# Kernel optimization log

Measured on AMD Instinct MI355X. Metric: run time of the kernel, lower is better.

## Reference

```python
"""Hybrid streaming encoder trunk: one inference step for two request groups that share weights.

Each of DEPTH layers is
  h  = RMSNorm(x)
  P  = h @ w_in                                  one combined input projection, columns partitioned:
       [conv x_in | conv B | conv C | rwkv r | rwkv k | rwkv v | decay lora-in | icl-rate lora-in |
        gate lora-in | branch gate (conv) | branch gate (rwkv)]
  conv branch  (LFM2 short conv): u = C * x_in ; y_c = (B * causal_depthwise_conv3(u)) @ w_out_conv
  rwkv branch  (RWKV-7 time mixing): token shift on projected columns, data-dependent decay,
       in-context learning rate a, generalized delta-rule matrix state per head,
       per-head GroupNorm + bonus term, sigmoid low-rank output gate; y_r = (...) @ w_out_rwkv
  x  = x + (sigmoid(gate_c) * y_c + sigmoid(gate_r) * y_r) @ w_o
  x  = x + relu(RMSNorm(x) @ w_up)^2 @ w_down
followed by one final RMSNorm.

Inputs:
  x_prompt   (BATCH, SEQ, D_MODEL)          first chunks of new streams (no history)
  x_sample   (DEC_BATCH, DEC_SEQ, D_MODEL)  next frames of running streams
  cache_conv (DEPTH, DEC_BATCH, CONV_WIDTH-1, D_CONV)   last 2 conv input rows (u = C * x_in)
  state_shift(DEPTH, DEC_BATCH, D_MODEL)                last normalised mixer input row h (token shift)
  state_wkv  (DEPTH, DEC_BATCH, N_RWKV_HEADS, HEAD_DIM, HEAD_DIM)  RWKV-7 state S[value, key]
  followed by the per-layer weights (leading DEPTH axis) and the final norm gain.

Returns the tuple
  (y_prompt        (BATCH, SEQ, D_MODEL),
   y_sample        (DEC_BATCH, DEC_SEQ, D_MODEL),
   new_conv_prompt (DEPTH, BATCH, CONV_WIDTH-1, D_CONV),
   new_shift_prompt(DEPTH, BATCH, D_MODEL),
   new_wkv_prompt  (DEPTH, BATCH, N_RWKV_HEADS, HEAD_DIM, HEAD_DIM),
   new_conv_sample (DEPTH, DEC_BATCH, CONV_WIDTH-1, D_CONV),
   new_shift_sample(DEPTH, DEC_BATCH, D_MODEL),
   new_wkv_sample  (DEPTH, DEC_BATCH, N_RWKV_HEADS, HEAD_DIM, HEAD_DIM))
"""
import math
import jax
import jax.numpy as jnp
from jax import lax

D_MODEL = 2048
BATCH = 4
SEQ = 4096
DEPTH = 4
DEC_BATCH = 16
DEC_SEQ = 64

D_CONV = D_MODEL // 2
D_RWKV = D_MODEL // 2
HEAD_DIM = 64
N_RWKV_HEADS = D_RWKV // HEAD_DIM
CONV_WIDTH = 3
DECAY_LORA = 64
AAA_LORA = 64
GATE_LORA = 128
D_FF = 4 * D_MODEL
RMS_EPS = 1e-6
GN_EPS = 64e-5
DECAY_SCALE = math.exp(-0.5)

OFF_CIN = 0
OFF_CB = OFF_CIN + D_CONV
OFF_CC = OFF_CB + D_CONV
OFF_R = OFF_CC + D_CONV
OFF_K = OFF_R + D_RWKV
OFF_V = OFF_K + D_RWKV
OFF_WL = OFF_V + D_RWKV
OFF_AL = OFF_WL + DECAY_LORA
OFF_GL = OFF_AL + AAA_LORA
OFF_GATE_CONV = OFF_GL + GATE_LORA
OFF_GATE_RWKV = OFF_GATE_CONV + D_MODEL
D_IN = OFF_GATE_RWKV + D_MODEL
D_SHIFT = OFF_GATE_CONV - OFF_R


def rmsnorm(x, g):
    xf = x.astype(jnp.float32)
    out = xf * lax.rsqrt(jnp.mean(xf * xf, axis=-1, keepdims=True) + RMS_EPS) * g.astype(jnp.float32)
    return out.astype(x.dtype)


def wkv_scan(S0, r, w, k, kk, a, v):
    """RWKV-7 per-token recurrence. Inputs (B,T,H,N) float32, S0 (B,H,N,N) [value,key].
    S_t = S_{t-1} diag(w_t) - (S_{t-1} kk_t)(a_t*kk_t)^T + v_t k_t^T ;  y_t = S_t r_t"""
    xs = tuple(jnp.moveaxis(t, 1, 0) for t in (r, w, k, kk, a, v))

    def step(S, inp):
        r_t, w_t, k_t, kk_t, a_t, v_t = inp
        sa = jnp.einsum('bhvk,bhk->bhv', S, kk_t)
        S = (S * w_t[:, :, None, :]
             - sa[..., None] * (kk_t * a_t)[:, :, None, :]
             + v_t[..., None] * k_t[:, :, None, :])
        y = jnp.einsum('bhvk,bhk->bhv', S, r_t)
        return S, y

    S_final, ys = lax.scan(step, S0, xs)
    return jnp.moveaxis(ys, 0, 1), S_final


def layer(x, conv_state, shift_state, wkv_state,
          norm1, w_in, mu_shift, conv_w, w0, w2, a0, a2, g2, k_k, k_a, r_k,
          ln_x_w, ln_x_b, w_out_conv, w_out_rwkv, w_o, norm2, w_up, w_down):
    Bsz, T, _ = x.shape
    h = rmsnorm(x, norm1)
    P = h @ w_in

    c_in = P[..., OFF_CIN:OFF_CB]
    c_b = P[..., OFF_CB:OFF_CC]
    c_c = P[..., OFF_CC:OFF_R]
    u = c_c * c_in
    u_pad = jnp.concatenate([conv_state.astype(u.dtype), u], axis=1)
    conv = sum(conv_w[j] * u_pad[:, j:j + T] for j in range(CONV_WIDTH))
    y_conv = (c_b * conv) @ w_out_conv
    new_conv = u_pad[:, T:]

    p_cur = P[..., OFF_R:OFF_GATE_CONV]
    p_first = shift_state.astype(h.dtype)[:, None, :] @ w_in[:, OFF_R:OFF_GATE_CONV]
    p_prev = jnp.concatenate([p_first, p_cur[:, :-1]], axis=1)
    p_mix = p_cur + mu_shift * (p_prev - p_cur)
    new_shift = h[:, -1]

    r = p_mix[..., OFF_R - OFF_R:OFF_K - OFF_R]
    k = p_mix[..., OFF_K - OFF_R:OFF_V - OFF_R]
    v = p_mix[..., OFF_V - OFF_R:OFF_WL - OFF_R]
    xw = p_mix[..., OFF_WL - OFF_R:OFF_AL - OFF_R]
    xa = p_mix[..., OFF_AL - OFF_R:OFF_GL - OFF_R]
    xg = p_mix[..., OFF_GL - OFF_R:]

    d = (w0 + jnp.tanh(xw) @ w2).astype(jnp.float32)
    w = jnp.exp(-DECAY_SCALE * jax.nn.sigmoid(d))
    a = jax.nn.sigmoid((a0 + xa @ a2).astype(jnp.float32))
    g = jax.nn.sigmoid(xg) @ g2

    heads = lambda t: t.astype(jnp.float32).reshape(Bsz, T, N_RWKV_HEADS, HEAD_DIM)
    rf, kf, vf, wf, af = heads(r), heads(k), heads(v), heads(w), heads(a)
    k_k_h = k_k.astype(jnp.float32).reshape(N_RWKV_HEADS, HEAD_DIM)
    k_a_h = k_a.astype(jnp.float32).reshape(N_RWKV_HEADS, HEAD_DIM)
    kk = kf * k_k_h
    kk = kk / jnp.maximum(jnp.sqrt(jnp.sum(kk * kk, axis=-1, keepdims=True)), 1e-12)
    kf = kf * (1.0 + (af - 1.0) * k_a_h)

    y, S_new = wkv_scan(wkv_state.astype(jnp.float32), rf, wf, kf, kk, af, vf)
    mean = jnp.mean(y, axis=-1, keepdims=True)
    var = jnp.mean(jnp.square(y - mean), axis=-1, keepdims=True)
    yn = ((y - mean) * lax.rsqrt(var + GN_EPS)).reshape(Bsz, T, D_RWKV)
    yn = yn * ln_x_w.astype(jnp.float32) + ln_x_b.astype(jnp.float32)
    bonus = jnp.sum(rf * kf * r_k.astype(jnp.float32), axis=-1, keepdims=True) * vf
    y_r = (yn + bonus.reshape(Bsz, T, D_RWKV)).astype(x.dtype) * g
    y_rwkv = y_r @ w_out_rwkv

    gate_c = jax.nn.sigmoid(P[..., OFF_GATE_CONV:OFF_GATE_RWKV])
    gate_r = jax.nn.sigmoid(P[..., OFF_GATE_RWKV:])
    x = x + (gate_c * y_conv + gate_r * y_rwkv) @ w_o

    h2 = rmsnorm(x, norm2)
    x = x + jnp.square(jax.nn.relu(h2 @ w_up)) @ w_down
    return x, new_conv, new_shift, S_new.astype(wkv_state.dtype)


def trunk(x, conv_states, shift_states, wkv_states,
          norm1, w_in, mu_shift, conv_w, w0, w2, a0, a2, g2, k_k, k_a, r_k,
          ln_x_w, ln_x_b, w_out_conv, w_out_rwkv, w_o, norm2, w_up, w_down, norm_f):
    convs, shifts, wkvs = [], [], []
    for l in range(DEPTH):
        x, c, s, S = layer(x, conv_states[l], shift_states[l], wkv_states[l],
                           norm1[l], w_in[l], mu_shift[l], conv_w[l], w0[l], w2[l], a0[l], a2[l],
                           g2[l], k_k[l], k_a[l], r_k[l], ln_x_w[l], ln_x_b[l], w_out_conv[l],
                           w_out_rwkv[l], w_o[l], norm2[l], w_up[l], w_down[l])
        convs.append(c)
        shifts.append(s)
        wkvs.append(S)
    return rmsnorm(x, norm_f), jnp.stack(convs), jnp.stack(shifts), jnp.stack(wkvs)


def setup_inputs(seed: int = 0) -> dict:
    key = jax.random.key(seed)
    ks = jax.random.split(key, 32)
    nrm = lambda k, shape, s: s * jax.random.normal(k, shape, jnp.float32)
    L = DEPTH
    return {
        "x_prompt": nrm(ks[0], (BATCH, SEQ, D_MODEL), 1.0),
        "x_sample": nrm(ks[1], (DEC_BATCH, DEC_SEQ, D_MODEL), 1.0),
        "cache_conv": nrm(ks[2], (L, DEC_BATCH, CONV_WIDTH - 1, D_CONV), 1.0),
        "state_shift": nrm(ks[3], (L, DEC_BATCH, D_MODEL), 1.0),
        "state_wkv": nrm(ks[4], (L, DEC_BATCH, N_RWKV_HEADS, HEAD_DIM, HEAD_DIM), 0.5),
        "norm1": 1.0 + nrm(ks[5], (L, D_MODEL), 0.02),
        "w_in": nrm(ks[6], (L, D_MODEL, D_IN), D_MODEL ** -0.5),
        "mu_shift": jax.random.uniform(ks[7], (L, D_SHIFT), jnp.float32),
        "conv_w": nrm(ks[8], (L, CONV_WIDTH, D_CONV), CONV_WIDTH ** -0.5),
        "w0": nrm(ks[9], (L, D_RWKV), 0.5),
        "w2": nrm(ks[10], (L, DECAY_LORA, D_RWKV), DECAY_LORA ** -0.5),
        "a0": nrm(ks[11], (L, D_RWKV), 0.1),
        "a2": nrm(ks[12], (L, AAA_LORA, D_RWKV), AAA_LORA ** -0.5),
        "g2": nrm(ks[13], (L, GATE_LORA, D_RWKV), GATE_LORA ** -0.5),
        "k_k": 0.85 + nrm(ks[14], (L, D_RWKV), 0.02),
        "k_a": 1.0 + nrm(ks[15], (L, D_RWKV), 0.02),
        "r_k": nrm(ks[16], (L, N_RWKV_HEADS, HEAD_DIM), 0.1),
        "ln_x_w": 1.0 + nrm(ks[17], (L, D_RWKV), 0.02),
        "ln_x_b": nrm(ks[18], (L, D_RWKV), 0.02),
        "w_out_conv": nrm(ks[19], (L, D_CONV, D_MODEL), D_CONV ** -0.5),
        "w_out_rwkv": nrm(ks[20], (L, D_RWKV, D_MODEL), D_RWKV ** -0.5),
        "w_o": nrm(ks[21], (L, D_MODEL, D_MODEL), D_MODEL ** -0.5),
        "norm2": 1.0 + nrm(ks[22], (L, D_MODEL), 0.02),
        "w_up": nrm(ks[23], (L, D_MODEL, D_FF), D_MODEL ** -0.5),
        "w_down": nrm(ks[24], (L, D_FF, D_MODEL), D_FF ** -0.5),
        "norm_f": 1.0 + nrm(ks[25], (D_MODEL,), 0.02),
    }


def reference(x_prompt, x_sample, cache_conv, state_shift, state_wkv,
              norm1, w_in, mu_shift, conv_w, w0, w2, a0, a2, g2, k_k, k_a, r_k,
              ln_x_w, ln_x_b, w_out_conv, w_out_rwkv, w_o, norm2, w_up, w_down, norm_f):
    dt = x_prompt.dtype
    zero_conv = jnp.zeros((DEPTH, BATCH, CONV_WIDTH - 1, D_CONV), dt)
    zero_shift = jnp.zeros((DEPTH, BATCH, D_MODEL), dt)
    zero_wkv = jnp.zeros((DEPTH, BATCH, N_RWKV_HEADS, HEAD_DIM, HEAD_DIM), state_wkv.dtype)
    y_prompt, conv_p, shift_p, wkv_p = trunk(
        x_prompt, zero_conv, zero_shift, zero_wkv,
        norm1, w_in, mu_shift, conv_w, w0, w2, a0, a2, g2, k_k, k_a, r_k,
        ln_x_w, ln_x_b, w_out_conv, w_out_rwkv, w_o, norm2, w_up, w_down, norm_f)
    y_sample, conv_s, shift_s, wkv_s = trunk(
        x_sample, cache_conv, state_shift, state_wkv,
        norm1, w_in, mu_shift, conv_w, w0, w2, a0, a2, g2, k_k, k_a, r_k,
        ln_x_w, ln_x_b, w_out_conv, w_out_rwkv, w_o, norm2, w_up, w_down, norm_f)
    return (y_prompt, y_sample, conv_p, shift_p, wkv_p, conv_s, shift_s, wkv_s)
```

## Files before the change

kernel.hip:

```cpp
#include <hip/hip_runtime.h>
#include <cstdio>
#include <cstdint>

#ifndef MK_ONE_LAUNCH
#define MK_ONE_LAUNCH 1
#endif

__device__ __forceinline__ int lane_id_asm() { int v; asm volatile("v_mbcnt_lo_u32_b32 %0, -1, 0\n\tv_mbcnt_hi_u32_b32 %0, -1, %0" : "=v"(v)); return v; }

namespace pg8 {
#define PG8_LAS __attribute__((address_space(3)))
#define PG8_GAS __attribute__((address_space(1)))
typedef unsigned short bf16_t;
typedef short bf16x8 __attribute__((ext_vector_type(8)));
typedef float f32x4 __attribute__((ext_vector_type(4)));
typedef unsigned u32x4 __attribute__((ext_vector_type(4)));
typedef unsigned u32x2 __attribute__((ext_vector_type(2)));
constexpr int BM = 256, BK = 64, HALF = 128, HTB = HALF * BK * 2, STAGE_BYTES = 8 * HTB, NXCD = 8;

__host__ __device__ __forceinline__ int lds_byte(int r, int c) { const int st = (r >> 4) * 2 + (c >> 5), rr = r & 15, cc = c & 31, ob = rr * 64 + cc * 2; return st * 1024 + (ob ^ (((ob >> 9) & 1) << 5)); }
__host__ __device__ __forceinline__ void stage_rc(int b, int& R, int& C) { const int st = b / 1024, sb = b % 1024, swz = sb ^ (((sb >> 9) & 1) << 5); R = (st >> 1) * 16 + swz / 64; C = (st & 1) * 32 + (swz % 64) / 2; }
__host__ __device__ __forceinline__ int perm32(int rho) { const int n = rho >> 4, i = rho & 15; return 8 * (i >> 2) + 4 * n + (i & 3); }

struct Unit { int pm, pn, kt0, nkt, ks; };
struct Gemm { const bf16_t* A; const bf16_t* Bt; int M, N, K; };

struct Order {
    int nM, nN, nwg, G, c, nX, x0, nktf, sk, WGM, xoff;
    __device__ void init(int nM_, int nN_, int G_, int c_, int K_, int nX_ = 0, int x0_ = 0, int sk_ = 0, int wgm_ = 4, int xoff_ = 0) { WGM = wgm_; xoff = xoff_; nM = nM_; nN = nN_; nwg = nM * nN; G = G_; c = c_; nX = nX_; x0 = x0_; nktf = K_ / BK; sk = sk_; }
    __device__ bool next(int i, Unit& u) const {
        const long L = (long)i * G + c; if (L >= nwg + nX + xoff) return false;
        u.kt0 = 0; u.nkt = nktf; u.ks = -1;
        if (L >= nwg) { const int j = (int)(L - nwg) - xoff; if (j < 0) return false;
            if (sk) { const int uu = j / sk; u.ks = j % sk; u.pm = nM + uu / nN; u.pn = uu % nN; u.nkt = nktf / sk; u.kt0 = u.ks * u.nkt; }
            else { u.pm = nM; u.pn = x0 + j; }
            return true; }
        int wgid = (int)L; { const int q = nwg / NXCD, r = nwg % NXCD, xcd = wgid % NXCD, off = wgid / NXCD; wgid = (xcd < r ? xcd * (q + 1) : r * (q + 1) + (xcd - r) * q) + off; }
        const int nig = WGM * nN, gid = wgid / nig, fm = gid * WGM, gsz = (nM - fm) < WGM ? (nM - fm) : WGM;
        u.pm = fm + ((wgid % nig) % gsz); u.pn = (wgid % nig) / gsz; return true;
    }
    __device__ __forceinline__ void a_ready(const Unit&) const {}
    __device__ __forceinline__ void done(const Unit&) const {}
};

typedef float f32x2c __attribute__((ext_vector_type(2)));
typedef __bf16 bf16x2c __attribute__((ext_vector_type(2)));
__device__ __forceinline__ unsigned cvt_pk_bf16(float lo, float hi) { const f32x2c f = {lo, hi}; return __builtin_bit_cast(unsigned, __builtin_convertvector(f, bf16x2c)); }
__device__ __forceinline__ float bf_lo(unsigned w) { return __builtin_bit_cast(float, w << 16); }
__device__ __forceinline__ float bf_hi(unsigned w) { return __builtin_bit_cast(float, w & 0xffff0000u); }
__device__ __forceinline__ float sigmoidf_(float x) { return __builtin_amdgcn_rcpf(1.0f + __expf(-x)); }

struct EpiBf16 {
    static constexpr bool PERM = true, AFTER_DRAIN = false;
    PG8_GAS bf16_t* O; int ldc; int act;
    __device__ __forceinline__ void operator()(const f32x4 (&acc)[2][2][4][2], const Unit& u, int wr, int wc, int fr, int fq) const {
        { const int l_ = lane_id_asm(); fr = l_ & 15; fq = l_ >> 4; }
        const int row0 = u.pm * BM + wr * 64 + fr, col0 = u.pn * BM + wc * 32 + 8 * fq;
#pragma unroll
        for (int ai = 0; ai < 2; ++ai)
#pragma unroll
            for (int m = 0; m < 4; ++m) { PG8_GAS bf16_t* rowp = O + (size_t)(row0 + ai * HALF + m * 16) * ldc + col0;
#pragma unroll
                for (int bj = 0; bj < 2; ++bj) { f32x4 v0 = acc[ai][bj][m][0], v1 = acc[ai][bj][m][1];
                    if (act) {
#pragma unroll
                        for (int j = 0; j < 4; ++j) { const float a = fmaxf(v0[j], 0.f), b = fmaxf(v1[j], 0.f); v0[j] = a * a; v1[j] = b * b; } }
                    u32x4 w; w.x = cvt_pk_bf16(v0[0], v0[1]); w.y = cvt_pk_bf16(v0[2], v0[3]); w.z = cvt_pk_bf16(v1[0], v1[1]); w.w = cvt_pk_bf16(v1[2], v1[3]);
                    *(PG8_GAS u32x4*)(rowp + bj * HALF) = w; } }
    }
};
struct EpiRes {
    static constexpr bool PERM = true, AFTER_DRAIN = false;
    const PG8_GAS bf16_t* Xin; PG8_GAS bf16_t* Xout; int ldc; PG8_GAS bf16_t* SL; int row0s;
    __device__ __forceinline__ void operator()(const f32x4 (&acc)[2][2][4][2], const Unit& u, int wr, int wc, int fr, int fq) const {
        { const int l_ = lane_id_asm(); fr = l_ & 15; fq = l_ >> 4; }
        const int row0 = u.pm * BM + wr * 64 + fr, col0 = u.pn * BM + wc * 32 + 8 * fq;
        if (u.ks >= 0) {
            PG8_GAS bf16_t* base = SL + ((size_t)u.ks * 1024 + (row0 - row0s)) * ldc + col0;
#pragma unroll
            for (int ai = 0; ai < 2; ++ai)
#pragma unroll
                for (int m = 0; m < 4; ++m)
#pragma unroll
                    for (int bj = 0; bj < 2; ++bj) { const f32x4 v0 = acc[ai][bj][m][0], v1 = acc[ai][bj][m][1];
                        u32x4 w; w.x = cvt_pk_bf16(v0[0], v0[1]); w.y = cvt_pk_bf16(v0[2], v0[3]); w.z = cvt_pk_bf16(v1[0], v1[1]); w.w = cvt_pk_bf16(v1[2], v1[3]);
                        *(PG8_GAS u32x4*)(base + (size_t)(ai * HALF + m * 16) * ldc + bj * HALF) = w; }
            return;
        }
#pragma unroll
        for (int ai = 0; ai < 2; ++ai) {
            u32x4 xv[4][2];
#pragma unroll
            for (int m = 0; m < 4; ++m)
#pragma unroll
                for (int bj = 0; bj < 2; ++bj) xv[m][bj] = *(const PG8_GAS u32x4*)(Xin + (size_t)(row0 + ai * HALF + m * 16) * ldc + col0 + bj * HALF);
#pragma unroll
            for (int m = 0; m < 4; ++m)
#pragma unroll
                for (int bj = 0; bj < 2; ++bj) { const u32x4 x = xv[m][bj]; const f32x4 v0 = acc[ai][bj][m][0], v1 = acc[ai][bj][m][1];
                    u32x4 w; w.x = cvt_pk_bf16(bf_lo(x.x) + v0[0], bf_hi(x.x) + v0[1]); w.y = cvt_pk_bf16(bf_lo(x.y) + v0[2], bf_hi(x.y) + v0[3]);
                    w.z = cvt_pk_bf16(bf_lo(x.z) + v1[0], bf_hi(x.z) + v1[1]); w.w = cvt_pk_bf16(bf_lo(x.w) + v1[2], bf_hi(x.w) + v1[3]);
                    *(PG8_GAS u32x4*)(Xout + (size_t)(row0 + ai * HALF + m * 16) * ldc + col0 + bj * HALF) = w; }
            asm volatile("" ::: "memory"); }
    }
};
struct EpiLora {
    static constexpr bool PERM = false, AFTER_DRAIN = false;
    PG8_GAS float* WD; PG8_GAS bf16_t* AA; PG8_GAS bf16_t* GG; const PG8_GAS float* w0; const PG8_GAS float* a0;
    __device__ __forceinline__ void operator()(const f32x4 (&acc)[2][2][4][2], const Unit& u, int wr, int wc, int fr, int fq) const {
        { const int l_ = lane_id_asm(); fr = l_ & 15; fq = l_ >> 4; }
        const int t = u.pn >> 2, row0 = u.pm * BM + wr * 64 + fr, col0 = (u.pn & 3) * BM + wc * 32 + 4 * fq;
        if (t == 2) {
#pragma unroll
            for (int ai = 0; ai < 2; ++ai)
#pragma unroll
                for (int m = 0; m < 4; ++m) { PG8_GAS bf16_t* rp = GG + (size_t)(row0 + ai * HALF + m * 16) * 1024 + col0;
#pragma unroll
                    for (int bj = 0; bj < 2; ++bj)
#pragma unroll
                        for (int n = 0; n < 2; ++n) { const f32x4 v = acc[ai][bj][m][n]; u32x2 w; w.x = cvt_pk_bf16(v[0], v[1]); w.y = cvt_pk_bf16(v[2], v[3]); *(PG8_GAS u32x2*)(rp + bj * HALF + n * 16) = w; } }
        } else if (t == 1) {
#pragma unroll
            for (int bj = 0; bj < 2; ++bj)
#pragma unroll
                for (int n = 0; n < 2; ++n) { const f32x4 bv = *(const PG8_GAS f32x4*)(a0 + col0 + bj * HALF + n * 16);
#pragma unroll
                    for (int ai = 0; ai < 2; ++ai)
#pragma unroll
                        for (int m = 0; m < 4; ++m) { f32x4 v = acc[ai][bj][m][n] + bv;
#pragma unroll
                            for (int j = 0; j < 4; ++j) v[j] = sigmoidf_(v[j]);
                            u32x2 w; w.x = cvt_pk_bf16(v[0], v[1]); w.y = cvt_pk_bf16(v[2], v[3]);
                            *(PG8_GAS u32x2*)(AA + (size_t)(row0 + ai * HALF + m * 16) * 1024 + col0 + bj * HALF + n * 16) = w; } }
        } else {
#pragma unroll
            for (int bj = 0; bj < 2; ++bj)
#pragma unroll
                for (int n = 0; n < 2; ++n) { const f32x4 bv = *(const PG8_GAS f32x4*)(w0 + col0 + bj * HALF + n * 16);
#pragma unroll
                    for (int ai = 0; ai < 2; ++ai)
#pragma unroll
                        for (int m = 0; m < 4; ++m) { f32x4 v = acc[ai][bj][m][n] + bv;
#pragma unroll
                            for (int j = 0; j < 4; ++j) v[j] = -0.60653065971263342f * sigmoidf_(v[j]);
                            *(PG8_GAS f32x4*)(WD + (size_t)(row0 + ai * HALF + m * 16) * 1024 + col0 + bj * HALF + n * 16) = v; } }
        }
    }
};
struct EpiGate {
    static constexpr bool PERM = true, AFTER_DRAIN = false;
    PG8_GAS bf16_t* Z; const PG8_GAS bf16_t* Pg; int ldp; int add; PG8_GAS bf16_t* SL; int row0s;
    __device__ __forceinline__ void operator()(const f32x4 (&acc)[2][2][4][2], const Unit& u, int wr, int wc, int fr, int fq) const {
        { const int l_ = lane_id_asm(); fr = l_ & 15; fq = l_ >> 4; }
        const int row0 = u.pm * BM + wr * 64 + fr, col0 = u.pn * BM + wc * 32 + 8 * fq;
        if (u.ks >= 0) {
            PG8_GAS bf16_t* base = SL + ((size_t)u.ks * 1024 + (row0 - row0s)) * 2048 + col0;
#pragma unroll
            for (int ai = 0; ai < 2; ++ai)
#pragma unroll
                for (int m = 0; m < 4; ++m)
#pragma unroll
                    for (int bj = 0; bj < 2; ++bj) { const f32x4 v0 = acc[ai][bj][m][0], v1 = acc[ai][bj][m][1];
                        u32x4 w; w.x = cvt_pk_bf16(v0[0], v0[1]); w.y = cvt_pk_bf16(v0[2], v0[3]); w.z = cvt_pk_bf16(v1[0], v1[1]); w.w = cvt_pk_bf16(v1[2], v1[3]);
                        *(PG8_GAS u32x4*)(base + (size_t)(ai * HALF + m * 16) * 2048 + bj * HALF) = w; }
            return;
        }
#pragma unroll
        for (int ai = 0; ai < 2; ++ai) {
            u32x4 gw[4][2], zo[4][2];
#pragma unroll
            for (int m = 0; m < 4; ++m) { const int row = row0 + ai * HALF + m * 16;
#pragma unroll
                for (int bj = 0; bj < 2; ++bj) { gw[m][bj] = *(const PG8_GAS u32x4*)(Pg + (size_t)row * ldp + col0 + bj * HALF);
                    zo[m][bj] = add ? *(const PG8_GAS u32x4*)(Z + (size_t)row * 2048 + col0 + bj * HALF) : (u32x4){0u, 0u, 0u, 0u}; } }
#pragma unroll
            for (int m = 0; m < 4; ++m) { const int row = row0 + ai * HALF + m * 16;
#pragma unroll
                for (int bj = 0; bj < 2; ++bj) { const u32x4 g = gw[m][bj], z = zo[m][bj];
                    f32x4 v0 = acc[ai][bj][m][0], v1 = acc[ai][bj][m][1];
                    v0[0] = v0[0] * sigmoidf_(bf_lo(g.x)) + bf_lo(z.x); v0[1] = v0[1] * sigmoidf_(bf_hi(g.x)) + bf_hi(z.x); v0[2] = v0[2] * sigmoidf_(bf_lo(g.y)) + bf_lo(z.y); v0[3] = v0[3] * sigmoidf_(bf_hi(g.y)) + bf_hi(z.y);
                    v1[0] = v1[0] * sigmoidf_(bf_lo(g.z)) + bf_lo(z.z); v1[1] = v1[1] * sigmoidf_(bf_hi(g.z)) + bf_hi(z.z); v1[2] = v1[2] * sigmoidf_(bf_lo(g.w)) + bf_lo(z.w); v1[3] = v1[3] * sigmoidf_(bf_hi(g.w)) + bf_hi(z.w);
                    u32x4 w; w.x = cvt_pk_bf16(v0[0], v0[1]); w.y = cvt_pk_bf16(v0[2], v0[3]); w.z = cvt_pk_bf16(v1[0], v1[1]); w.w = cvt_pk_bf16(v1[2], v1[3]);
                    *(PG8_GAS u32x4*)(Z + (size_t)row * 2048 + col0 + bj * HALF) = w; } }
            asm volatile("" ::: "memory"); }
    }
};

template <class Epi, class Sched, bool ALIGN_EPI = false, bool SP2 = false>
__device__ __forceinline__ void gemm_phase(PG8_LAS unsigned char* lds, const Gemm g, const Sched& S, const Epi& E, int wid_in) {
    const int lane_ = lane_id_asm();
    const int wid = __builtin_amdgcn_readfirstlane(wid_in), lane = lane_, tid = wid * 64 + lane, wr = wid >> 2, wc = wid & 3, fr = lane & 15, fq = lane >> 4;
    const int K = g.K;
    unsigned voffA[2], voffB[2];
#pragma unroll
    for (int i = 0; i < 2; ++i) { int R, C; stage_rc(tid * 16 + i * 8192, R, C); const int Rb = Epi::PERM ? ((R & ~31) + perm32(R & 31)) : R;
        voffA[i] = (unsigned)(R * K + C) * 2u; voffB[i] = (unsigned)(Rb * K + C) * 2u; }
    const size_t kstep = (size_t)(BK * 2);
    const size_t hstep = (size_t)HALF * K * 2;
    const size_t tstep = 2 * hstep;
    const unsigned ldsw = (unsigned)wid * 1024u;
    const int aoff = lds_byte(wr * 64 + fr, fq * 8), boff = lds_byte(wc * 32 + fr, fq * 8);
#define PG8_SA(b, h) (((b) * 2 + (h)) * HTB)
#define PG8_SB(b, h) ((4 + (b) * 2 + (h)) * HTB)
#define PG8_STAGE(bufoff, gbase, voff) do { _Pragma("unroll") for (int _i = 0; _i < 2; ++_i) \
        __builtin_amdgcn_global_load_lds((const unsigned*)((const char*)(gbase) + (voff)[_i]), (PG8_LAS unsigned*)(lds + (bufoff) + ldsw + _i * 8192), 16, 0, 0); } while (0)
#define PG8_LDA(dst, b, h) do { _Pragma("unroll") for (int m = 0; m < 4; ++m) _Pragma("unroll") for (int k = 0; k < 2; ++k) dst[m][k] = *(const PG8_LAS bf16x8*)(lds + PG8_SA(b, h) + aoff + m * 2048 + k * 1024); } while (0)
#define PG8_LDB(dst, b, h) do { _Pragma("unroll") for (int n = 0; n < 2; ++n) _Pragma("unroll") for (int k = 0; k < 2; ++k) dst[n][k] = *(const PG8_LAS bf16x8*)(lds + PG8_SB(b, h) + boff + n * 2048 + k * 1024); } while (0)
#define PG8_MMA(ai, bj, At, Bt) do { __builtin_amdgcn_s_setprio(1); _Pragma("unroll") for (int m = 0; m < 4; ++m) _Pragma("unroll") for (int n = 0; n < 2; ++n) _Pragma("unroll") for (int k = 0; k < 2; ++k) \
        acc[ai][bj][m][n] = __builtin_amdgcn_mfma_f32_16x16x32_bf16(Bt[n][k], At[m][k], acc[ai][bj][m][n], 0, 0, 0); __builtin_amdgcn_s_setprio(0); } while (0)
#define PG8_WAIT_V(n) asm volatile("s_waitcnt vmcnt(" #n ")" ::: "memory")
#define PG8_WAIT_L(n) asm volatile("s_waitcnt lgkmcnt(" #n ")" ::: "memory")
#define PG8_BAR __builtin_amdgcn_s_barrier()
#define PG8_SCHED __builtin_amdgcn_sched_barrier(0)
    Unit cur, nxt; int ui = 0;
    if (!S.next(0, cur)) return;
    f32x4 acc[2][2][4][2];
#pragma unroll
    for (int a = 0; a < 2; ++a)
#pragma unroll
        for (int b = 0; b < 2; ++b)
#pragma unroll
            for (int m = 0; m < 4; ++m)
#pragma unroll
                for (int n = 0; n < 2; ++n) acc[a][b][m][n] = (f32x4){0.f, 0.f, 0.f, 0.f};
    bf16x8 At[4][2], B0[2][2], B1[2][2];
    const char* cA = (const char*)g.A + (size_t)cur.pm * tstep + (size_t)cur.kt0 * kstep; const char* cB = (const char*)g.Bt + (size_t)cur.pn * tstep + (size_t)cur.kt0 * kstep;
    S.a_ready(cur);
    if constexpr (SP2) {
        PG8_STAGE(PG8_SB(0, 0), cB, voffB); PG8_STAGE(PG8_SB(0, 1), cB + hstep, voffB); PG8_STAGE(PG8_SA(0, 0), cA, voffA); PG8_STAGE(PG8_SA(0, 1), cA + hstep, voffA);
        if (wr == 1) PG8_BAR;
        PG8_WAIT_V(2); PG8_BAR;
        PG8_STAGE(PG8_SB(1, 0), cB + kstep, voffB); PG8_STAGE(PG8_SA(1, 0), cA + kstep, voffA); PG8_STAGE(PG8_SB(1, 1), cB + hstep + kstep, voffB);
        PG8_WAIT_V(6); PG8_BAR;
    } else {
        PG8_STAGE(PG8_SB(0, 0), cB, voffB); PG8_STAGE(PG8_SA(0, 0), cA, voffA); PG8_STAGE(PG8_SB(0, 1), cB + hstep, voffB); PG8_STAGE(PG8_SA(0, 1), cA + hstep, voffA);
        if (wr == 1) PG8_BAR;
        PG8_WAIT_V(4); PG8_BAR;
        PG8_STAGE(PG8_SB(1, 0), cB + kstep, voffB); PG8_STAGE(PG8_SA(1, 0), cA + kstep, voffA); PG8_STAGE(PG8_SB(1, 1), cB + hstep + kstep, voffB);
        PG8_WAIT_V(6); PG8_BAR;
    }
    for (;;) {
        const bool has_next = S.next(ui + 1, nxt);
        const char* nA = has_next ? (const char*)g.A + (size_t)nxt.pm * tstep + (size_t)nxt.kt0 * kstep : cA; const char* nB = has_next ? (const char*)g.Bt + (size_t)nxt.pn * tstep + (size_t)nxt.kt0 * kstep : cB;
        const int nt = cur.nkt;
        for (int t = 0; t < nt; t += 2) {
            const bool last = (t == nt - 2);
            const char* a1 = cA + (size_t)(t + 1) * kstep;
            const char* a2 = last ? nA : cA + (size_t)(t + 2) * kstep; const char* b2 = last ? nB : cB + (size_t)(t + 2) * kstep;
            const char* a3 = a2 + kstep; const char* b3 = b2 + kstep;
            if (last && has_next) S.a_ready(nxt);
            if constexpr (SP2) {
            PG8_LDB(B0, 0, 0); PG8_LDB(B1, 0, 1); PG8_SCHED; PG8_LDA(At, 0, 0); PG8_STAGE(PG8_SA(1, 1), a1 + hstep, voffA);
            PG8_WAIT_V(8); PG8_WAIT_L(0); PG8_BAR; PG8_MMA(0, 0, At, B0); PG8_MMA(0, 1, At, B1); PG8_BAR; PG8_SCHED;
            PG8_LDA(At, 0, 1); PG8_STAGE(PG8_SB(0, 0), b2, voffB); PG8_STAGE(PG8_SB(0, 1), b2 + hstep, voffB); PG8_STAGE(PG8_SA(0, 0), a2, voffA);
            PG8_WAIT_V(8); PG8_WAIT_L(0); PG8_BAR; PG8_MMA(1, 0, At, B0); PG8_MMA(1, 1, At, B1); PG8_BAR; PG8_SCHED;
            PG8_LDB(B0, 1, 0); PG8_LDB(B1, 1, 1); PG8_SCHED; PG8_LDA(At, 1, 0); PG8_STAGE(PG8_SA(0, 1), a2 + hstep, voffA);
            PG8_WAIT_V(8); PG8_WAIT_L(0); PG8_BAR; PG8_MMA(0, 0, At, B0); PG8_MMA(0, 1, At, B1); PG8_BAR; PG8_SCHED;
            PG8_LDA(At, 1, 1); PG8_STAGE(PG8_SB(1, 0), b3, voffB); PG8_STAGE(PG8_SB(1, 1), b3 + hstep, voffB); PG8_STAGE(PG8_SA(1, 0), a3, voffA);
            PG8_WAIT_V(8); PG8_WAIT_L(0); PG8_BAR; PG8_MMA(1, 0, At, B0); PG8_MMA(1, 1, At, B1); PG8_BAR; PG8_SCHED;
            } else {
            PG8_LDB(B0, 0, 0); PG8_SCHED; PG8_LDA(At, 0, 0); PG8_STAGE(PG8_SA(1, 1), a1 + hstep, voffA);
            PG8_WAIT_L(8); PG8_BAR; PG8_WAIT_L(0); PG8_MMA(0, 0, At, B0); PG8_BAR; PG8_SCHED;
            PG8_LDB(B1, 0, 1); PG8_STAGE(PG8_SB(0, 0), b2, voffB);
            PG8_BAR; PG8_WAIT_L(0); PG8_MMA(0, 1, At, B1); PG8_BAR;
            PG8_LDA(At, 0, 1); PG8_STAGE(PG8_SA(0, 0), a2, voffA);
            PG8_BAR; PG8_WAIT_L(0); PG8_MMA(1, 0, At, B0); PG8_BAR; PG8_SCHED;
            PG8_STAGE(PG8_SB(0, 1), b2 + hstep, voffB);
            PG8_WAIT_V(6); PG8_BAR; PG8_MMA(1, 1, At, B1); PG8_BAR;
            PG8_LDB(B0, 1, 0); PG8_SCHED; PG8_LDA(At, 1, 0); PG8_STAGE(PG8_SA(0, 1), a2 + hstep, voffA);
            PG8_WAIT_L(8); PG8_BAR; PG8_WAIT_L(0); PG8_MMA(0, 0, At, B0); PG8_BAR; PG8_SCHED;
            PG8_LDB(B1, 1, 1); PG8_STAGE(PG8_SB(1, 0), b3, voffB);
            PG8_BAR; PG8_WAIT_L(0); PG8_MMA(0, 1, At, B1); PG8_BAR;
            PG8_LDA(At, 1, 1); PG8_STAGE(PG8_SA(1, 0), a3, voffA);
            PG8_BAR; PG8_WAIT_L(0); PG8_MMA(1, 0, At, B0); PG8_BAR; PG8_SCHED;
            PG8_STAGE(PG8_SB(1, 1), b3 + hstep, voffB);
            PG8_WAIT_V(6); PG8_BAR; PG8_MMA(1, 1, At, B1); PG8_BAR;
            }
        }
        if constexpr (ALIGN_EPI) { if (wr == 0) PG8_BAR; }
        E(acc, cur, wr, wc, fr, fq); S.done(cur);
        if (!has_next) break;
#pragma unroll
        for (int a = 0; a < 2; ++a)
#pragma unroll
            for (int b = 0; b < 2; ++b)
#pragma unroll
                for (int m = 0; m < 4; ++m)
#pragma unroll
                    for (int n = 0; n < 2; ++n) acc[a][b][m][n] = (f32x4){0.f, 0.f, 0.f, 0.f};
        cur = nxt; cA = nA; cB = nB; ++ui;
        if constexpr (ALIGN_EPI) { if (wr == 1) PG8_BAR; }
    }
    PG8_WAIT_V(0);
    if constexpr (!ALIGN_EPI) { if (wr == 0) PG8_BAR; }
    PG8_BAR;
#undef PG8_SA
#undef PG8_SB
#undef PG8_STAGE
#undef PG8_LDA
#undef PG8_LDB
#undef PG8_MMA
#undef PG8_WAIT_V
#undef PG8_WAIT_L
#undef PG8_BAR
#undef PG8_SCHED
}
}

constexpr int NWAVES = 8;
constexpr int D = 2048, DC = 1024, NH = 16, HD = 64, DIN = 10496, DFF = 8192, NL = 4;
constexpr int TP = 4096, TS = 64, BP = 4, BS = 16;
constexpr int MP = BP * TP, MS = BS * TS, M = MP + MS, MA = M + 256;
constexpr int OFF_CB = 1024, OFF_CC = 2048, OFF_R = 3072, OFF_GC = 6400, OFF_GR = 8448, DSHIFT = 3328;
constexpr float RMS_EPS = 1e-6f, GN_EPS = 64e-5f;
constexpr size_t O_YP = 0, O_YS = (size_t)MP * D, O_CONVP = O_YS + (size_t)MS * D, O_SHIFTP = O_CONVP + (size_t)NL * BP * 2 * DC, O_WKVP = O_SHIFTP + (size_t)NL * BP * D,
                 O_CONVS = O_WKVP + (size_t)NL * BP * NH * HD * HD, O_SHIFTS = O_CONVS + (size_t)NL * BS * 2 * DC, O_WKVS = O_SHIFTS + (size_t)NL * BS * D, O_END = O_WKVS + (size_t)NL * BS * NH * HD * HD;
constexpr size_t MiB = 1u << 20;
constexpr size_t WS_CTL = 0, CTL_ZERO_BYTES = 1 * MiB;
constexpr size_t SZ_WIN = (size_t)DIN * D * 2, SZ_WOC = (size_t)D * DC * 2, SZ_WO = (size_t)D * D * 2, SZ_WUP = (size_t)DFF * D * 2, SZ_WLORA = (size_t)3072 * 256 * 2;
constexpr size_t WS_WIN = 1 * MiB, WS_WOC = WS_WIN + NL * SZ_WIN, WS_WOR = WS_WOC + NL * SZ_WOC, WS_WO = WS_WOR + NL * SZ_WOC, WS_WUP = WS_WO + NL * SZ_WO, WS_WDN = WS_WUP + NL * SZ_WUP,
                 WS_WLORA = WS_WDN + NL * SZ_WUP;
constexpr size_t WS_HB = WS_WLORA + NL * SZ_WLORA;
constexpr size_t WS_PU = WS_HB + (size_t)MA * D * 2;
constexpr size_t WS_ACONV = WS_PU + (size_t)MA * DIN * 2;
constexpr size_t WS_ARWKV = WS_ACONV + (size_t)M * DC * 2;
constexpr size_t WS_RKV = WS_ARWKV + (size_t)M * DC * 2;
constexpr size_t WS_WD = WS_RKV + (size_t)M * 3072 * 2;
constexpr size_t WS_AA = WS_WD + (size_t)M * DC * 4;
constexpr size_t WS_GG = WS_AA + (size_t)M * DC * 4;
constexpr size_t WS_LL = WS_GG + (size_t)M * DC * 2;
constexpr size_t WS_END = WS_LL + (size_t)M * 256 * 2;
static_assert(WS_END <= 1375731712ull, "workspace map exceeds 4 x largest tensor");
static_assert((size_t)M * DFF * 2 <= (size_t)MA * DIN * 2 && (size_t)M * D * 2 <= (size_t)M * 3072 * 2, "overlays");
constexpr int CW_BAR = 4096;

constexpr int RING_OFF = 0, RING_BYTES = 131072;
constexpr int LDSCTL_OFF = RING_BYTES, MISC_OFF = LDSCTL_OFF + 320;
constexpr int LDS_BYTES = 147456;

#define GAS __attribute__((address_space(1)))
#define LAS __attribute__((address_space(3)))
typedef unsigned short bf16;
typedef unsigned v4u __attribute__((ext_vector_type(4)));
typedef unsigned v2u __attribute__((ext_vector_type(2)));
typedef float f32x4 __attribute__((ext_vector_type(4)));
typedef GAS unsigned gu32;
#define RLX_AGENT __ATOMIC_RELAXED, __HIP_MEMORY_SCOPE_AGENT
#define LDS_WAIT() asm volatile("s_waitcnt lgkmcnt(0)" ::: "memory")
#define VM_WAIT() asm volatile("s_waitcnt vmcnt(0)" ::: "memory")
__device__ __forceinline__ unsigned pk2(float lo, float hi) { return pg8::cvt_pk_bf16(lo, hi); }
__device__ __forceinline__ unsigned f2bf(float f) { return pk2(f, f) & 0xffffu; }
using pg8::bf_lo; using pg8::bf_hi; using pg8::sigmoidf_;

#define XB_TMO      128
#define XB_XCNT(j)  (256  + 64 * (j))
#define XB_XSUB(j)  (1280 + 64 * (j))
#define XB_XGEN(j)  (2304 + 64 * (j))
#define XB_TOP      3328
#define XB_TOPGEN   3392
#define XCD_BAR_WORDS 3456
#define XB_SPIN_CAP (1u << 18)
__device__ __forceinline__ unsigned xb_ld(unsigned* p)              { return __hip_atomic_load(p, __ATOMIC_RELAXED, __HIP_MEMORY_SCOPE_AGENT); }
__device__ __forceinline__ unsigned xb_add(unsigned* p, unsigned v) { return __hip_atomic_fetch_add(p, v, __ATOMIC_RELAXED, __HIP_MEMORY_SCOPE_AGENT); }
__device__ __forceinline__ unsigned xb_xcc_id() { return (unsigned)__builtin_amdgcn_s_getreg((3 << 11) | 20) & 0xFu; }
#define XB_SPIN(cond, bar) do { unsigned _sp = 0; while (cond) { __builtin_amdgcn_s_sleep(1); \
    if ((++_sp & 255u) == 0u) { if (xb_ld(&(bar)[XB_TMO])) break; if (_sp > XB_SPIN_CAP) { atomicAdd(&(bar)[XB_TMO], 1u); break; } } } } while (0)
struct XcdBarrier { unsigned* bar; unsigned x; volatile LAS unsigned* st; int wave; };
__device__ __forceinline__ bool xb_t0(int wave) { return wave == 0 && lane_id_asm() == 0; }
__device__ __forceinline__ XcdBarrier xcd_barrier_post(unsigned* bar, volatile LAS unsigned* st, int wave) {
    XcdBarrier b; b.bar = bar; b.x = xb_xcc_id(); b.st = st; b.wave = wave;
    if (xb_t0(wave)) (void)xb_add(&bar[XB_XCNT(b.x)], 1u);
    return b;
}
__device__ __forceinline__ void xcd_barrier_complete(unsigned* bar, unsigned x, unsigned& nloc, unsigned& nx) {
    const unsigned G = gridDim.x * gridDim.y * gridDim.z;
    unsigned sum, cnt, mine, sp = 0u;
    for (;;) {
        sum = 0u; cnt = 0u; mine = 0u;
#pragma unroll
        for (unsigned j = 0; j < 16; ++j) { const unsigned c = xb_ld(&bar[XB_XCNT(j)]); sum += c; cnt += (c > 0u) ? 1u : 0u; mine = (j == x) ? c : mine; }
        if (sum == G) break;
        __builtin_amdgcn_s_sleep(1);
        if ((++sp & 255u) == 0u) { if (xb_ld(&bar[XB_TMO])) break; if (sp > XB_SPIN_CAP) { atomicAdd(&bar[XB_TMO], 1u); break; } }
    }
    nloc = mine > 0u ? mine : 1u; nx = cnt > 0u ? cnt : 1u;
}
__device__ __forceinline__ void xcd_barrier(const XcdBarrier& b) {
    asm volatile("s_waitcnt vmcnt(0)" ::: "memory");
    __syncthreads();
    if (xb_t0(b.wave)) {
        unsigned* bar = b.bar; unsigned bx = b.x;
        asm volatile("" : "+s"(bar), "+s"(bx));
        __builtin_amdgcn_s_waitcnt(0);
        unsigned nloc = b.st[0], nx = b.st[1];
        if (nloc == 0u) { xcd_barrier_complete(bar, bx, nloc, nx); b.st[0] = nloc; b.st[1] = nx; }
        const unsigned old = xb_add(&bar[XB_XSUB(bx)], 1u);
        const unsigned gen = old / nloc;
        if (old + 1u == (gen + 1u) * nloc) {
            __builtin_amdgcn_fence(__ATOMIC_RELEASE, "agent");
            asm volatile("s_waitcnt vmcnt(0)" ::: "memory");
            const unsigned og = xb_add(&bar[XB_TOP], 1u);
            const unsigned tg = og / nx;
            if (og + 1u == (tg + 1u) * nx) xb_add(&bar[XB_TOPGEN], 1u);
            else XB_SPIN(xb_ld(&bar[XB_TOPGEN]) == tg, bar);
            __builtin_amdgcn_fence(__ATOMIC_ACQUIRE, "agent");
            xb_add(&bar[XB_XGEN(bx)], 1u);
            asm volatile("s_waitcnt vmcnt(0)" ::: "memory");
        } else {
            XB_SPIN(xb_ld(&bar[XB_XGEN(bx)]) == gen, bar);
            __builtin_amdgcn_fence(__ATOMIC_ACQUIRE, "agent");
            asm volatile("s_waitcnt vmcnt(0)" ::: "memory");
        }
    }
    __syncthreads();
}

struct Args { const float* in[26]; float* out; unsigned char* ws; int st_lo, st_hi; };
struct Frame {
    LAS unsigned char* lds;
    int wave, vcu, G;
    float* out; unsigned char* ws;
};
typedef const unsigned char __attribute__((address_space(4)))* kptr_t;
__device__ __forceinline__ kptr_t kargs() { kptr_t p = (kptr_t)__builtin_amdgcn_kernarg_segment_ptr(); asm volatile("" : "+s"(p)); return p; }
#define INP(k) (*(const float* const __attribute__((address_space(4)))*)(ka + 8 * (k)))
template <class T> __device__ __forceinline__ T* launder_s(T* p) { asm volatile("" : "+s"(p)); return p; }
template <class T> __device__ __forceinline__ LAS T* launder_l(LAS T* p) { asm volatile("" : "+v"(p)); return p; }
__device__ __forceinline__ int launder_si(int v) { asm volatile("" : "+s"(v)); return v; }
__device__ __forceinline__ int launder_v(int v) { asm volatile("" : "+v"(v)); return v; }
__device__ __forceinline__ void lds_barrier() { asm volatile("s_waitcnt lgkmcnt(0)" ::: "memory"); __builtin_amdgcn_s_barrier(); asm volatile("" ::: "memory"); }
template <int CTRL> __device__ __forceinline__ float dppf(float v) { return __builtin_bit_cast(float, __builtin_amdgcn_mov_dpp(__builtin_bit_cast(int, v), CTRL, 0xf, 0xf, true)); }
__device__ __forceinline__ float wave_sum(float v) {
    v += dppf<0xB1>(v); v += dppf<0x4E>(v); v += dppf<0x141>(v); v += dppf<0x140>(v);
    return (__builtin_bit_cast(float, __builtin_amdgcn_readlane(__builtin_bit_cast(int, v), 0)) + __builtin_bit_cast(float, __builtin_amdgcn_readlane(__builtin_bit_cast(int, v), 16))) +
           (__builtin_bit_cast(float, __builtin_amdgcn_readlane(__builtin_bit_cast(int, v), 32)) + __builtin_bit_cast(float, __builtin_amdgcn_readlane(__builtin_bit_cast(int, v), 48)));
}
__device__ __forceinline__ float sum8(float v) { v += dppf<0xB1>(v); v += dppf<0x4E>(v); v += dppf<0x141>(v); return v; }

__device__ __forceinline__ void p0_transpose_item(const float* W, int K, int N, bf16* WT, LAS float* scr, int item, int lane) {
    const int nblk = N / 32, kb = item / nblk, nb = item % nblk, k0 = 64 * kb, n0 = 32 * nb;
#pragma unroll 8
    for (int i = 0; i < 32; ++i) { const int kk = 2 * i + (lane >> 5); scr[kk * 33 + (lane & 31)] = ((const GAS float*)W)[(size_t)(k0 + kk) * N + n0 + (lane & 31)]; }
    LDS_WAIT(); asm volatile("" ::: "memory");
    const int c = lane & 7;
#pragma unroll
    for (int j = 0; j < 4; ++j) { const int n = (lane >> 3) + 8 * j; const LAS float* s = scr + (8 * c) * 33 + n;
        v4u o; o.x = pk2(s[0 * 33], s[1 * 33]); o.y = pk2(s[2 * 33], s[3 * 33]); o.z = pk2(s[4 * 33], s[5 * 33]); o.w = pk2(s[6 * 33], s[7 * 33]);
        *(GAS v4u*)(WT + (size_t)(n0 + n) * K + k0 + 8 * c) = o; }
    LDS_WAIT(); asm volatile("" ::: "memory");
}

__device__ __forceinline__ void phase_prologue(Frame& F) {
    const kptr_t ka = kargs(); const int lane = lane_id_asm(), tid = F.wave * 64 + lane; (void)tid; (void)ka;
    unsigned char* const ws_ = launder_s(F.ws); float* const out_ = launder_s(F.out); (void)ws_; (void)out_;
    LAS float* scr = (LAS float*)(F.lds + RING_OFF + F.wave * 16384);
    const int gw = launder_si(F.vcu * NWAVES + F.wave), NGW = F.G * NWAVES;
    constexpr int I_IN = (D / 64) * (DIN / 32), I_OC = (DC / 64) * (D / 32), I_O = (D / 64) * (D / 32), I_UP = (D / 64) * (DFF / 32), I_DN = (DFF / 64) * (D / 32);
    constexpr int PER_L = I_IN + 2 * I_OC + I_O + I_UP + I_DN, NITEMS = NL * PER_L;
    for (int it = gw; it < NITEMS; it += NGW) {
        const int l = it / PER_L; int r = it % PER_L;
        if (r < I_IN) { p0_transpose_item(INP(6) + (size_t)l * D * DIN, D, DIN, (bf16*)(ws_ + WS_WIN + l * SZ_WIN), scr, r, lane); continue; } r -= I_IN;
        if (r < I_OC) { p0_transpose_item(INP(19) + (size_t)l * DC * D, DC, D, (bf16*)(ws_ + WS_WOC + l * SZ_WOC), scr, r, lane); continue; } r -= I_OC;
        if (r < I_OC) { p0_transpose_item(INP(20) + (size_t)l * DC * D, DC, D, (bf16*)(ws_ + WS_WOR + l * SZ_WOC), scr, r, lane); continue; } r -= I_OC;
        if (r < I_O) { p0_transpose_item(INP(21) + (size_t)l * D * D, D, D, (bf16*)(ws_ + WS_WO + l * SZ_WO), scr, r, lane); continue; } r -= I_O;
        if (r < I_UP) { p0_transpose_item(INP(23) + (size_t)l * D * DFF, D, DFF, (bf16*)(ws_ + WS_WUP + l * SZ_WUP), scr, r, lane); continue; } r -= I_UP;
        p0_transpose_item(INP(24) + (size_t)l * DFF * D, DFF, D, (bf16*)(ws_ + WS_WDN + l * SZ_WUP), scr, r, lane);
    }
    const int gt = (F.vcu * NWAVES + F.wave) * 64 + lane, NGT = NGW * 64;
    for (int it = gt; it < NL * 3072 * 32; it += NGT) {
        const int l = it / (3072 * 32), rr = it % (3072 * 32), n = rr >> 5, k0 = (rr & 31) * 8;
        float v[8];
#pragma unroll
        for (int j = 0; j < 8; ++j) { const int k = k0 + j; float x = 0.f;
            if (n < 1024) { if (k < 64) x = ((const GAS float*)INP(10))[((size_t)l * 64 + k) * 1024 + n]; }
            else if (n < 2048) { if (k >= 64 && k < 128) x = ((const GAS float*)INP(12))[((size_t)l * 64 + (k - 64)) * 1024 + (n - 1024)]; }
            else { if (k >= 128) x = ((const GAS float*)INP(13))[((size_t)l * 128 + (k - 128)) * 1024 + (n - 2048)]; }
            v[j] = x; }
        v4u o; o.x = pk2(v[0], v[1]); o.y = pk2(v[2], v[3]); o.z = pk2(v[4], v[5]); o.w = pk2(v[6], v[7]);
        *(GAS v4u*)((bf16*)(ws_ + WS_WLORA + l * SZ_WLORA) + (size_t)n * 256 + k0) = o;
    }
}

__device__ __forceinline__ void unpack8(const v4u w, float (&f)[8]) { f[0] = bf_lo(w.x); f[1] = bf_hi(w.x); f[2] = bf_lo(w.y); f[3] = bf_hi(w.y); f[4] = bf_lo(w.z); f[5] = bf_hi(w.z); f[6] = bf_lo(w.w); f[7] = bf_hi(w.w); }
__device__ __forceinline__ v4u pack8(const float (&f)[8]) { v4u o; o.x = pk2(f[0], f[1]); o.y = pk2(f[2], f[3]); o.z = pk2(f[4], f[5]); o.w = pk2(f[6], f[7]); return o; }
__device__ __forceinline__ void phase_norm(Frame& F, int l, int mode) {
    const kptr_t ka = kargs(); const int lane = lane_id_asm(), tid = F.wave * 64 + lane; (void)tid; (void)ka;
    unsigned char* const ws_ = launder_s(F.ws); float* const out_ = launder_s(F.out); (void)ws_; (void)out_;
    const int gw = launder_si(F.vcu * NWAVES + F.wave), NGW = F.G * NWAVES;
    GAS bf16* XB = (GAS bf16*)out_; GAS bf16* XS = (GAS bf16*)(ws_ + WS_RKV); GAS bf16* HB = (GAS bf16*)(ws_ + WS_HB);
    const float* gain = (mode == 0) ? INP(5) + (size_t)l * D : (mode == 1) ? INP(22) + (size_t)l * D : INP(25);
    if (mode == 0 && gw < BS) {
        const int j = gw; GAS v2u* o8 = (GAS v2u*)(HB + (size_t)(M + j) * D) + lane;
#pragma unroll
        for (int q = 0; q < 8; ++q) { const f32x4 s = *((const GAS f32x4*)(INP(3) + ((size_t)l * BS + j) * D) + lane + 64 * q); v2u w; w.x = pk2(s.x, s.y); w.y = pk2(s.z, s.w); o8[64 * q] = w; }
    }
    f32x4 g[4][2];
#pragma unroll
    for (int q = 0; q < 4; ++q) { const GAS f32x4* gp = (const GAS f32x4*)(gain + q * 512 + lane * 8); g[q][0] = gp[0]; g[q][1] = gp[1]; }
    const bool from_in = (mode == 0 && l == 0);
    const GAS bf16* XR = (mode == 2) ? XS : XB;
    GAS bf16* XW = (mode == 1 && l == NL - 1) ? XS : XB;
    f32x4 nf[4][2]; v4u nb[4];
#define NORM_LOAD(mm) do { if (from_in) { const float* src_ = ((mm) < MP) ? INP(0) + (size_t)(mm) * D : INP(1) + (size_t)((mm) - MP) * D; \
            _Pragma("unroll") for (int q = 0; q < 4; ++q) { const GAS f32x4* p_ = (const GAS f32x4*)(src_ + q * 512 + lane * 8); nf[q][0] = p_[0]; nf[q][1] = p_[1]; } } \
        else { _Pragma("unroll") for (int q = 0; q < 4; ++q) nb[q] = *(const GAS v4u*)(XR + (size_t)(mm) * D + q * 512 + lane * 8); } } while (0)
    if (gw < M) NORM_LOAD(gw);
    for (int m = gw; m < M; m += NGW) {
        float v[4][8];
        if (from_in) {
#pragma unroll
            for (int q = 0; q < 4; ++q) { v[q][0] = nf[q][0].x; v[q][1] = nf[q][0].y; v[q][2] = nf[q][0].z; v[q][3] = nf[q][0].w; v[q][4] = nf[q][1].x; v[q][5] = nf[q][1].y; v[q][6] = nf[q][1].z; v[q][7] = nf[q][1].w; } }
        else {
#pragma unroll
            for (int q = 0; q < 4; ++q) unpack8(nb[q], v[q]); }
        if (m + NGW < M) NORM_LOAD(m + NGW);
        const bool slab = (m >= MP) && !from_in;
        if (slab) { const GAS bf16* SL = (const GAS bf16*)(ws_ + WS_WD) + (size_t)(m - MP) * D;
#pragma unroll
            for (int hq = 0; hq < 2; ++hq) {
                v4u sv[2][8];
#pragma unroll
                for (int q = 0; q < 2; ++q)
#pragma unroll
                    for (int k8 = 0; k8 < 8; ++k8) sv[q][k8] = *(const GAS v4u*)(SL + (size_t)k8 * MS * D + (2 * hq + q) * 512 + lane * 8);
#pragma unroll
                for (int q = 0; q < 2; ++q)
#pragma unroll
                    for (int k8 = 0; k8 < 8; ++k8) { float p[8]; unpack8(sv[q][k8], p);
#pragma unroll
                        for (int j = 0; j < 8; ++j) v[2 * hq + q][j] += p[j]; } } }
        if (from_in || (slab && mode != 2)) {
#pragma unroll
            for (int q = 0; q < 4; ++q) { const v4u w = pack8(v[q]); *(GAS v4u*)(XW + (size_t)m * D + q * 512 + lane * 8) = w; unpack8(w, v[q]); } }
        float s = 0.f;
#pragma unroll
        for (int q = 0; q < 4; ++q)
#pragma unroll
            for (int j = 0; j < 8; ++j) s += v[q][j] * v[q][j];
        const float rstd = __builtin_amdgcn_rsqf(wave_sum(s) * (1.f / D) + RMS_EPS);
#pragma unroll
        for (int q = 0; q < 4; ++q) { v[q][0] *= rstd * g[q][0].x; v[q][1] *= rstd * g[q][0].y; v[q][2] *= rstd * g[q][0].z; v[q][3] *= rstd * g[q][0].w; v[q][4] *= rstd * g[q][1].x; v[q][5] *= rstd * g[q][1].y; v[q][6] *= rstd * g[q][1].z; v[q][7] *= rstd * g[q][1].w; }
        if (mode == 2) {
#pragma unroll
            for (int q = 0; q < 4; ++q) { GAS f32x4* o = (GAS f32x4*)(out_ + (size_t)m * D + q * 512 + lane * 8); o[0] = (f32x4){v[q][0], v[q][1], v[q][2], v[q][3]}; o[1] = (f32x4){v[q][4], v[q][5], v[q][6], v[q][7]}; }
            continue; }
#pragma unroll
        for (int q = 0; q < 4; ++q) *(GAS v4u*)(HB + (size_t)m * D + q * 512 + lane * 8) = pack8(v[q]);
        if (mode == 0) {
            float* so = nullptr;
            if (m < MP) { if ((m & (TP - 1)) == TP - 1) so = out_ + O_SHIFTP + ((size_t)l * BP + (m >> 12)) * D; }
            else { const int ms = m - MP; if ((ms & (TS - 1)) == TS - 1) so = out_ + O_SHIFTS + ((size_t)l * BS + (ms >> 6)) * D; }
            if (so) {
#pragma unroll
                for (int q = 0; q < 4; ++q) { GAS f32x4* o = (GAS f32x4*)(so + q * 512 + lane * 8); o[0] = (f32x4){v[q][0], v[q][1], v[q][2], v[q][3]}; o[1] = (f32x4){v[q][4], v[q][5], v[q][6], v[q][7]}; } }
        }
    }
#undef NORM_LOAD
}

__device__ __forceinline__ void phase_mix(Frame& F, int l) {
    const kptr_t ka = kargs(); const int lane = lane_id_asm(), tid = F.wave * 64 + lane; (void)tid; (void)ka;
    unsigned char* const ws_ = launder_s(F.ws); float* const out_ = launder_s(F.out); (void)ws_; (void)out_;
    const int gw = launder_si(F.vcu * NWAVES + F.wave), NGW = F.G * NWAVES;
    const GAS bf16* P = (const GAS bf16*)(ws_ + WS_PU);
    GAS bf16* ACONV = (GAS bf16*)(ws_ + WS_ACONV); GAS bf16* RKV = (GAS bf16*)(ws_ + WS_RKV); GAS bf16* LL = (GAS bf16*)(ws_ + WS_LL);
    const GAS float* mu = (const GAS float*)(INP(7) + (size_t)l * DSHIFT); const GAS float* cw = (const GAS float*)(INP(8) + (size_t)l * 3 * DC);
    constexpr int NITEM = (M / 8) * 9;
    for (int it = gw; it < NITEM; it += NGW) {
        const int tb = it / 9, ch = it - tb * 9, m0 = tb * 8;
        int b, t0, T; bool samp;
        if (m0 < MP) { b = m0 >> 12; t0 = m0 & (TP - 1); T = TP; samp = false; } else { const int ms = m0 - MP; b = ms >> 6; t0 = ms & (TS - 1); T = TS; samp = true; }
        const GAS bf16* p0 = P + (size_t)m0 * DIN;
        if (ch < 2) {
            const int c = ch * 512 + lane * 8;
            v4u rin[10], rcc[10], rcb[8];
#pragma unroll
            for (int i = 0; i < 10; ++i) if (i >= 2 || t0 > 0) { rin[i] = *(const GAS v4u*)(p0 + (ptrdiff_t)(i - 2) * DIN + c); rcc[i] = *(const GAS v4u*)(p0 + (ptrdiff_t)(i - 2) * DIN + OFF_CC + c); }
#pragma unroll
            for (int i = 0; i < 8; ++i) rcb[i] = *(const GAS v4u*)(p0 + (size_t)i * DIN + OFF_CB + c);
            float w0[8], w1[8], w2[8];
            { const f32x4 a0 = *(const GAS f32x4*)(cw + c), a1 = *(const GAS f32x4*)(cw + c + 4), b0 = *(const GAS f32x4*)(cw + DC + c), b1 = *(const GAS f32x4*)(cw + DC + c + 4), c0 = *(const GAS f32x4*)(cw + 2 * DC + c), c1 = *(const GAS f32x4*)(cw + 2 * DC + c + 4);
              w0[0] = a0.x; w0[1] = a0.y; w0[2] = a0.z; w0[3] = a0.w; w0[4] = a1.x; w0[5] = a1.y; w0[6] = a1.z; w0[7] = a1.w;
              w1[0] = b0.x; w1[1] = b0.y; w1[2] = b0.z; w1[3] = b0.w; w1[4] = b1.x; w1[5] = b1.y; w1[6] = b1.z; w1[7] = b1.w;
              w2[0] = c0.x; w2[1] = c0.y; w2[2] = c0.z; w2[3] = c0.w; w2[4] = c1.x; w2[5] = c1.y; w2[6] = c1.z; w2[7] = c1.w; }
            float um2[8], um1[8];
            if (t0 > 0) { float x[8], y[8]; unpack8(rin[0], x); unpack8(rcc[0], y);
#pragma unroll
                for (int j = 0; j < 8; ++j) um2[j] = x[j] * y[j];
                unpack8(rin[1], x); unpack8(rcc[1], y);
#pragma unroll
                for (int j = 0; j < 8; ++j) um1[j] = x[j] * y[j]; }
            else if (samp) { const GAS float* cst = (const GAS float*)(INP(2) + ((size_t)l * BS + b) * 2 * DC) + c;
#pragma unroll
                for (int j = 0; j < 8; ++j) { um2[j] = cst[j]; um1[j] = cst[DC + j]; } }
            else {
#pragma unroll
                for (int j = 0; j < 8; ++j) { um2[j] = 0.f; um1[j] = 0.f; } }
            GAS float* cout = (GAS float*)out_ + (samp ? O_CONVS + ((size_t)l * BS + b) * 2 * DC : O_CONVP + ((size_t)l * BP + b) * 2 * DC) + c;
            const bool lastb = (t0 + 8 == T);
#pragma unroll
            for (int i = 0; i < 8; ++i) { float x[8], y[8], cb[8], u[8], o[8]; unpack8(rin[i + 2], x); unpack8(rcc[i + 2], y); unpack8(rcb[i], cb);
#pragma unroll
                for (int j = 0; j < 8; ++j) { u[j] = x[j] * y[j]; o[j] = cb[j] * (w0[j] * um2[j] + w1[j] * um1[j] + w2[j] * u[j]); um2[j] = um1[j]; um1[j] = u[j]; }
                *(GAS v4u*)(ACONV + (size_t)(m0 + i) * DC + c) = pack8(o);
                if (lastb && i >= 6) {
#pragma unroll
                    for (int j = 0; j < 8; ++j) cout[(size_t)(i - 6) * DC + j] = u[j]; } }
        } else {
            const int cl = (ch - 2) * 512 + lane * 8;
            if (cl < DSHIFT) {
                v4u rc[9];
                const GAS bf16* pm1 = (t0 > 0) ? p0 - DIN : (samp ? P + (size_t)(M + b) * DIN : nullptr);
                if (pm1) rc[0] = *(const GAS v4u*)(pm1 + OFF_R + cl); else rc[0] = (v4u){0u, 0u, 0u, 0u};
#pragma unroll
                for (int i = 0; i < 8; ++i) rc[i + 1] = *(const GAS v4u*)(p0 + (size_t)i * DIN + OFF_R + cl);
                float muv[8];
                { const f32x4 a0 = *(const GAS f32x4*)(mu + cl), a1 = *(const GAS f32x4*)(mu + cl + 4); muv[0] = a0.x; muv[1] = a0.y; muv[2] = a0.z; muv[3] = a0.w; muv[4] = a1.x; muv[5] = a1.y; muv[6] = a1.z; muv[7] = a1.w; }
                float prv[8]; unpack8(rc[0], prv);
#pragma unroll
                for (int i = 0; i < 8; ++i) { float cur[8], mx[8]; unpack8(rc[i + 1], cur);
#pragma unroll
                    for (int j = 0; j < 8; ++j) { mx[j] = cur[j] + muv[j] * (prv[j] - cur[j]); prv[j] = cur[j]; }
                    if (ch < 8) *(GAS v4u*)(RKV + (size_t)(m0 + i) * 3072 + cl) = pack8(mx);
                    else { const int q = cl - 3072;
                        if (q < 64) {
#pragma unroll
                            for (int j = 0; j < 8; ++j) mx[j] = tanhf(mx[j]);
                        } else if (q >= 128) {
#pragma unroll
                            for (int j = 0; j < 8; ++j) mx[j] = sigmoidf_(mx[j]);
                        }
                        *(GAS v4u*)(LL + (size_t)(m0 + i) * 256 + q) = pack8(mx); } }
            }
        }
    }
}

__device__ __forceinline__ void phase_zred(Frame& F) {
    const int lane = lane_id_asm();
    unsigned char* const ws_ = launder_s(F.ws);
    const int gw = launder_si(F.vcu * NWAVES + F.wave), NGW = F.G * NWAVES;
    const GAS bf16* P = (const GAS bf16*)(ws_ + WS_PU); GAS bf16* Z = (GAS bf16*)(ws_ + WS_RKV);
    const GAS bf16* SC_ = (const GAS bf16*)(ws_ + WS_WD); const GAS bf16* SR_ = (const GAS bf16*)(ws_ + WS_AA);
    for (int it = gw; it < MS * 4; it += NGW) {
        const int r = it >> 2, q = it & 3; const size_t m = (size_t)MP + r;
        { const int c = q * 512 + lane * 8;
            float gc[8], gr[8], sc[8], sr[8], o[8];
            const v4u gcw = *(const GAS v4u*)(P + m * DIN + OFF_GC + c), grw = *(const GAS v4u*)(P + m * DIN + OFF_GR + c);
            v4u ca[4], cb[4];
#pragma unroll
            for (int k4 = 0; k4 < 4; ++k4) { const size_t off = ((size_t)k4 * MS + r) * D + c; ca[k4] = *(const GAS v4u*)(SC_ + off); cb[k4] = *(const GAS v4u*)(SR_ + off); }
            unpack8(gcw, gc); unpack8(grw, gr);
#pragma unroll
            for (int j = 0; j < 8; ++j) { sc[j] = 0.f; sr[j] = 0.f; }
#pragma unroll
            for (int k4 = 0; k4 < 4; ++k4) { float pa[8], pb[8]; unpack8(ca[k4], pa); unpack8(cb[k4], pb);
#pragma unroll
                for (int j = 0; j < 8; ++j) { sc[j] += pa[j]; sr[j] += pb[j]; } }
#pragma unroll
            for (int j = 0; j < 8; ++j) o[j] = sigmoidf_(gc[j]) * sc[j] + sigmoidf_(gr[j]) * sr[j];
            *(GAS v4u*)(Z + m * D + c) = pack8(o); }
    }
}

constexpr int NCHUNK = BP * NH * (TP / 64) + BS * NH;
constexpr int CP = 72;
constexpr int L_QK = 0, L_RT = 9216, L_KT = 18432, L_BT = 27648, L_VT = 36864, L_KHT = 46080, L_BHT = 55296, L_LB = 64512, L_AKK = 73728, L_ARK = 82944, L_ARB = 92160,
              L_XF = 101376, XP = 68, L_LD = L_XF + 64 * XP * 4, L_WC = L_LD + 4096, L_GT = L_WC + 256, L_TB = L_GT + 2048, TBP = 40, L_END1 = L_TB + 64 * TBP * 2, ATP = 32;
static_assert(L_END1 <= RING_BYTES && 128 * ATP * 2 <= 9216, "scan1 LDS map");
typedef short bf16x8 __attribute__((ext_vector_type(8)));
__device__ __forceinline__ f32x4 mma16(bf16x8 a, bf16x8 b, f32x4 c) { return __builtin_amdgcn_mfma_f32_16x16x32_bf16(a, b, c, 0, 0, 0); }
__device__ __forceinline__ bf16x8 frag(const LAS bf16* base, int blk, int ks, int lane) { return *(const LAS bf16x8*)(base + (16 * blk + (lane & 15)) * CP + 32 * ks + 8 * (lane >> 4)); }
__device__ __forceinline__ v2u pack4(const f32x4 v) { v2u o; o.x = pk2(v[0], v[1]); o.y = pk2(v[2], v[3]); return o; }
__device__ __forceinline__ void chunk_coords(int cidx, int& m0, int& h) {
    if (cidx < BP * NH * 64) { const int b = cidx >> 10; h = (cidx >> 6) & 15; m0 = b * TP + (cidx & 63) * 64; }
    else { const int q = cidx - BP * NH * 64; h = q & 15; m0 = MP + (q >> 4) * TS; }
}

__device__ __forceinline__ void phase_scan1(Frame& F, int l) {
    const kptr_t ka = kargs(); const int lane0 = lane_id_asm(); (void)ka;
    unsigned char* const ws_ = launder_s(F.ws);
    LAS unsigned char* const B0 = F.lds + RING_OFF;
    LAS bf16* QK = launder_l((LAS bf16*)(B0 + L_QK)); LAS bf16* RT = launder_l((LAS bf16*)(B0 + L_RT)); LAS bf16* KT = launder_l((LAS bf16*)(B0 + L_KT)); LAS bf16* BT = KT + 64 * CP;
    LAS bf16* VT = launder_l((LAS bf16*)(B0 + L_VT)); LAS bf16* KHT = launder_l((LAS bf16*)(B0 + L_KHT)); LAS bf16* BHT = launder_l((LAS bf16*)(B0 + L_BHT));
    LAS bf16* LB = launder_l((LAS bf16*)(B0 + L_LB)); LAS bf16* AKK = launder_l((LAS bf16*)(B0 + L_AKK)); LAS bf16* ARK = launder_l((LAS bf16*)(B0 + L_ARK)); LAS bf16* ARB = launder_l((LAS bf16*)(B0 + L_ARB));
    LAS bf16* PT = KT; LAS bf16* U0T = BT;
    LAS float* XF = launder_l((LAS float*)(B0 + L_XF)); LAS float* LD = launder_l((LAS float*)(B0 + L_LD)); LAS float* WC = LD + 1024; LAS float* GT = WC + 64;
    LAS bf16* ACCT = AKK;
    LAS bf16* TBt = (LAS bf16*)(GT + 512);
    GAS bf16* RKV = (GAS bf16*)(ws_ + WS_RKV); GAS float* WD = (GAS float*)(ws_ + WS_WD); GAS bf16* AA = (GAS bf16*)(ws_ + WS_AA); GAS float* BON = (GAS float*)(ws_ + WS_LL);
    const GAS float* k_k = (const GAS float*)(INP(14) + (size_t)l * DC); const GAS float* k_a = (const GAS float*)(INP(15) + (size_t)l * DC); const GAS float* r_k = (const GAS float*)(INP(16) + (size_t)l * DC);
    const int w = F.wave, G = F.G;
    const int tm = w >> 1, tn0 = (w & 1) * 2;
#define STAGE_LANE const int lane = launder_v(lane0), fr = lane & 15, fq = lane >> 4, tid = w * 64 + lane; (void)fr; (void)fq; (void)tid
    { const int lane = launder_v(lane0); for (int i = w * 64 + lane; i < 64 * TBP * 2 / 4; i += NWAVES * 64) ((LAS unsigned*)TBt)[i] = 0u; }
    unsigned rvw[8], kvw[8], vvw[8], avw[8]; float lwv[8];
#define SCAN1_LOAD(ci) do { const int lane = launder_v(lane0); int m0_, h_; chunk_coords((ci), m0_, h_); \
        const GAS bf16* rp = RKV + (size_t)(m0_ + 8 * w) * 3072 + h_ * 64; const GAS float* wp = WD + (size_t)(m0_ + 8 * w) * DC + h_ * 64; const GAS bf16* ap = AA + (size_t)(m0_ + 8 * w) * DC + h_ * 64; \
        _Pragma("unroll") for (int i = 0; i < 8; ++i) { \
            rvw[i] = rp[i * 3072 + lane]; kvw[i] = rp[i * 3072 + 1024 + lane]; vvw[i] = rp[i * 3072 + 2048 + lane]; lwv[i] = wp[i * DC + lane]; avw[i] = ap[i * DC + lane]; } } while (0)
    for (int cidx = (int)blockIdx.x; cidx < NCHUNK; cidx += G) {
        int m0, h; chunk_coords(cidx, m0, h);
        if (cidx == (int)blockIdx.x) SCAN1_LOAD(cidx);
        float khv[8], bhv[8], rv[8], kv[8], vv[8], av[8];
#pragma unroll
        for (int i = 0; i < 8; ++i) { rv[i] = __builtin_bit_cast(float, rvw[i] << 16); kv[i] = __builtin_bit_cast(float, kvw[i] << 16); vv[i] = __builtin_bit_cast(float, vvw[i] << 16); av[i] = __builtin_bit_cast(float, avw[i] << 16); }
        {   STAGE_LANE; const int col = h * 64 + lane;
        float pre[8]; { float run = 0.f;
#pragma unroll
            for (int i = 0; i < 8; ++i) { run += lwv[i]; pre[i] = run; }
            GT[w * 64 + lane] = run; }
        lds_barrier();
        float offs = 0.f, tot = 0.f;
#pragma unroll
        for (int g = 0; g < 8; ++g) { const float x = GT[g * 64 + lane]; tot += x; offs += (g < w) ? x : 0.f; }
        const float kkc = k_k[col], kac = k_a[col], rkc = r_k[col]; float bonv = 0.f;
#pragma unroll
        for (int i = 0; i < 8; ++i) { const int t = 8 * w + i;
            const float kkr = kv[i] * kkc, ss = wave_sum(kkr * kkr), kk = kkr * __builtin_amdgcn_rsqf(fmaxf(ss, 1e-24f));
            const float kp = kv[i] * (1.0f + (av[i] - 1.0f) * kac), bb = kk * av[i];
            const float bon = wave_sum(rv[i] * kp * rkc);
            bonv = (lane == i) ? bon : bonv;
            const float cs = offs + pre[i], e_in = __expf(cs), e_ng = __builtin_amdgcn_rcpf(e_in), e_ex = __expf(cs - lwv[i]), e_h = __expf(tot - cs);
            QK[t * CP + lane] = (bf16)f2bf(kk * e_ex); RT[t * CP + lane] = (bf16)f2bf(rv[i] * e_in); KT[t * CP + lane] = (bf16)f2bf(kp * e_ng); BT[t * CP + lane] = (bf16)f2bf(bb * e_ng);
            khv[i] = kp * e_h; bhv[i] = bb * e_h; }
        { STAGE_LANE; *(LAS v4u*)(KHT + lane * CP + 8 * w) = pack8(khv); *(LAS v4u*)(BHT + lane * CP + 8 * w) = pack8(bhv); *(LAS v4u*)(VT + lane * CP + 8 * w) = pack8(vv); }
        if (w == 0) WC[lane] = __expf(tot);
        if (lane < 8) BON[(size_t)(m0 + 8 * w + lane) * NH + h] = bonv;
        }
        if (cidx + G < NCHUNK) SCAN1_LOAD(cidx + G);
        lds_barrier();
        {   STAGE_LANE; bf16x8 aq[2], ar[2];
#pragma unroll
            for (int ks = 0; ks < 2; ++ks) { aq[ks] = frag(QK, tm, ks, lane); ar[ks] = frag(RT, tm, ks, lane); }
#pragma unroll
            for (int q = 0; q < 2; ++q) { const int tn = tn0 + q;
                f32x4 aL = {0.f, 0.f, 0.f, 0.f}, aKK = aL, aRK = aL, aRB = aL;
#pragma unroll
                for (int ks = 0; ks < 2; ++ks) { const bf16x8 bb = frag(BT, tn, ks, lane), bk = frag(KT, tn, ks, lane);
                    aL = mma16(bb, aq[ks], aL); aKK = mma16(bk, aq[ks], aKK); aRK = mma16(bk, ar[ks], aRK); aRB = mma16(bb, ar[ks], aRB); }
                const int t = 16 * tm + fr, s0 = 16 * tn + 4 * fq;
                f32x4 mL, mKK, mRK, mRB, mD;
#pragma unroll
                for (int r = 0; r < 4; ++r) { const int sI = s0 + r; const bool lt = sI < t, le = sI <= t;
                    mKK[r] = lt ? aKK[r] : 0.f; mRK[r] = le ? aRK[r] : 0.f; mRB[r] = le ? aRB[r] : 0.f; mL[r] = (tn < tm) ? aL[r] : 0.f; mD[r] = lt ? aL[r] : 0.f; }
                *(LAS v2u*)(AKK + t * CP + s0) = pack4(mKK); *(LAS v2u*)(ARK + t * CP + s0) = pack4(mRK); *(LAS v2u*)(ARB + t * CP + s0) = pack4(mRB); *(LAS v2u*)(LB + t * CP + s0) = pack4(mL);
                if (tn == tm) *(LAS f32x4*)(LD + (tm * 16 + fr) * 16 + 4 * fq) = mD; }
        }
        lds_barrier();
        {   STAGE_LANE; bf16x8 a_[2];
#pragma unroll
            for (int ks = 0; ks < 2; ++ks) a_[ks] = frag(AKK, tm, ks, lane);
#pragma unroll
            for (int q = 0; q < 2; ++q) { const int tn = tn0 + q; f32x4 acc = {0.f, 0.f, 0.f, 0.f};
#pragma unroll
                for (int ks = 0; ks < 2; ++ks) acc = mma16(frag(VT, tn, ks, lane), a_[ks], acc);
                *(LAS f32x4*)(XF + (16 * tm + fr) * XP + 16 * tn + 4 * fq) = acc; }
            if (w == 0) { const int bb = lane >> 4, cc = lane & 15; float x[16];
                f32x4 Lr[16][4];
#pragma unroll
                for (int t = 1; t < 16; ++t)
#pragma unroll
                    for (int q4 = 0; q4 < (t + 3) / 4; ++q4) Lr[t][q4] = *(const LAS f32x4*)(LD + (bb * 16 + t) * 16 + 4 * q4);
#pragma unroll
                for (int t = 0; t < 16; ++t) { float acc = (t == cc) ? 1.f : 0.f;
#pragma unroll
                    for (int sI = 0; sI < t; ++sI) acc -= Lr[t][sI >> 2][sI & 3] * x[sI];
                    x[t] = acc; }
#pragma unroll
                for (int t = 0; t < 16; ++t) TBt[(bb * 16 + t) * TBP + cc] = (bf16)f2bf(x[t]); }
        }
        lds_barrier();
        {   STAGE_LANE; unsigned zz = 0u; asm volatile("" : "+v"(zz));
            for (int i = lane; i < 16 * CP * 2 / 16; i += 64) ((LAS v4u*)(PT + 16 * w * CP))[i] = (v4u){zz, zz, zz, zz};
            if (lane < 32) *(LAS v4u*)(ACCT + (16 * w + (lane >> 1)) * ATP + 16 + 8 * (lane & 1)) = (v4u){zz, zz, zz, zz}; asm volatile("" ::: "memory");
#pragma unroll
            for (int i = 0; i < 4; ++i) {
                f32x4 acc = {0.f, 0.f, 0.f, 0.f};
#pragma unroll
                for (int ks = 0; ks < (i + 1) / 2; ++ks) acc = mma16(frag(PT, w, ks, lane), frag(LB, i, ks, lane), acc);
                const int c0 = 16 * w + 4 * fq;
                f32x4 rhs;
                if (w < 4) { const v2u qv = *(const LAS v2u*)(QK + (16 * i + fr) * CP + c0); rhs = (f32x4){bf_lo(qv.x), bf_hi(qv.x), bf_lo(qv.y), bf_hi(qv.y)}; }
                else rhs = *(const LAS f32x4*)(XF + (16 * i + fr) * XP + c0 - 64);
                rhs = rhs - acc;
#pragma unroll
                for (int r = 0; r < 4; ++r) ACCT[(c0 + r) * ATP + fr] = (bf16)f2bf(rhs[r]);
                asm volatile("" ::: "memory");
                const bf16x8 ta = *(const LAS bf16x8*)(TBt + (16 * i + fr) * TBP + 8 * fq), tb = *(const LAS bf16x8*)(ACCT + (16 * w + fr) * ATP + 8 * fq);
                const f32x4 o = mma16(ta, tb, (f32x4){0.f, 0.f, 0.f, 0.f});
                *(LAS v2u*)(PT + (16 * w + fr) * CP + 16 * i + 4 * fq) = pack4(o);
                asm volatile("" ::: "memory");
            }
        }
        lds_barrier();
        {   STAGE_LANE; bf16x8 aRK[2], aRB[2], aPT[2], aVT[2], aU0[2];
#pragma unroll
            for (int ks = 0; ks < 2; ++ks) { aRK[ks] = frag(ARK, tm, ks, lane); aRB[ks] = frag(ARB, tm, ks, lane); aPT[ks] = frag(PT, tm, ks, lane); aVT[ks] = frag(VT, tm, ks, lane); aU0[ks] = frag(U0T, tm, ks, lane); }
#pragma unroll
            for (int q = 0; q < 2; ++q) { const int tn = tn0 + q; const f32x4 z = {0.f, 0.f, 0.f, 0.f};
                f32x4 y0a = z, y0b = z, qh = z, mc = z, nca = z, ncb = z;
#pragma unroll
                for (int ks = 0; ks < 2; ++ks) { const bf16x8 bVT = frag(VT, tn, ks, lane), bU0 = frag(U0T, tn, ks, lane), bPT = frag(PT, tn, ks, lane), bBH = frag(BHT, tn, ks, lane), bKH = frag(KHT, tn, ks, lane);
                    y0a = mma16(bVT, aRK[ks], y0a); y0b = mma16(bU0, aRB[ks], y0b); qh = mma16(bPT, aRB[ks], qh); mc = mma16(aPT[ks], bBH, mc); nca = mma16(bKH, aVT[ks], nca); ncb = mma16(bBH, aU0[ks], ncb); }
                const int row = 16 * tm + fr, c0 = 16 * tn + 4 * fq; const size_t mrow = (size_t)(m0 + row);
                *(GAS v2u*)(RKV + mrow * 3072 + h * 64 + c0) = pack4(y0a - y0b);
                { const v2u rt = *(const LAS v2u*)(RT + row * CP + c0); const f32x4 rtf = {bf_lo(rt.x), bf_hi(rt.x), bf_lo(rt.y), bf_hi(rt.y)};
                  *(GAS v2u*)(RKV + mrow * 3072 + 1024 + h * 64 + c0) = pack4(rtf - qh); }
                { const int jj = 16 * tn + fr, i0m = 16 * tm + 4 * fq; const float wc = WC[jj]; f32x4 d;
#pragma unroll
                  for (int r = 0; r < 4; ++r) d[r] = ((i0m + r == jj) ? wc : 0.f) - mc[r];
                  *(GAS v2u*)((GAS bf16*)WD + (size_t)(m0 + jj) * 2048 + h * 128 + i0m) = pack4(d); }
                *(GAS v2u*)(AA + mrow * DC + h * 64 + c0) = pack4(nca - ncb); }
        }
        lds_barrier();
    }
}

__device__ __forceinline__ void phase_scan2(Frame& F, int l) {
    const kptr_t ka = kargs(); const int lane = lane_id_asm(), tid = F.wave * 64 + lane; (void)ka;
    unsigned char* const ws_ = launder_s(F.ws); float* const out_ = launder_s(F.out);
    LAS bf16* MT = launder_l((LAS bf16*)(F.lds + RING_OFF));
    LAS float* NB = (LAS float*)(MT + 2 * 64 * CP);
    LAS bf16* SH = (LAS bf16*)(NB + 2 * 1024);
    LAS bf16* SL = SH + 16 * CP;
    const GAS bf16* WDb = (const GAS bf16*)(ws_ + WS_WD); const GAS bf16* AAb = (const GAS bf16*)(ws_ + WS_AA); GAS bf16* SC = (GAS bf16*)(ws_ + WS_HB);
    const int G = F.G, w = F.wave, fr = lane & 15, fq = lane >> 4;
    const int mrow = tid >> 3, mc8 = (tid & 7) * 8;
    constexpr int NPI = BP * NH * 4, NSI = BS * NH * 4;
    for (int item = (int)blockIdx.x; item < NPI + NSI; item += G) {
        const bool samp = item >= NPI; const int q = samp ? item - NPI : item, seq = q >> 2, rq = q & 3, b = seq >> 4, h = seq & 15;
        const int nch = samp ? 1 : TP / 64, cidx0 = samp ? BP * NH * 64 + seq : seq * 64, m0 = samp ? MP + b * TS : b * TP;
        f32x4 sD = {0.f, 0.f, 0.f, 0.f};
        if (samp && w < 4) { const GAS float* sp = (const GAS float*)(INP(4) + ((((size_t)l * BS + b) * NH + h) * HD + rq * 16 + 4 * fq) * HD + 16 * w + fr);
#pragma unroll
            for (int r = 0; r < 4; ++r) sD[r] = sp[r * 64]; }
#define S2_SPLIT() do { if (w < 4) { _Pragma("unroll") for (int r = 0; r < 4; ++r) { const unsigned hb = f2bf(sD[r]); const float lo = sD[r] - bf_lo(hb); \
            SH[(4 * fq + r) * CP + 16 * w + fr] = (bf16)hb; SL[(4 * fq + r) * CP + 16 * w + fr] = (bf16)f2bf(lo); } } } while (0)
        S2_SPLIT();
        v4u am, an, bm, bn, cm, cn, dm, dn;
#define S2_LOAD(st, M_, N_) do { if ((st) < nch) { const size_t mb_ = (size_t)(m0 + (st) * 64); \
            M_ = *(const GAS v4u*)(WDb + (mb_ + mrow) * 2048 + h * 128 + mc8); \
            if (tid < 128) N_ = *(const GAS v4u*)(AAb + (mb_ + rq * 16 + mrow) * DC + h * 64 + mc8); } } while (0)
#define S2_STORE(buf, M_, N_) do { *(LAS v4u*)(MT + (buf) * 64 * CP + mrow * CP + mc8) = M_; \
            if (tid < 128) { LAS float* np_ = NB + (buf) * 1024 + mrow * 64 + mc8; \
                *(LAS f32x4*)np_ = (f32x4){bf_lo(N_.x), bf_hi(N_.x), bf_lo(N_.y), bf_hi(N_.y)}; *(LAS f32x4*)(np_ + 4) = (f32x4){bf_lo(N_.z), bf_hi(N_.z), bf_lo(N_.w), bf_hi(N_.w)}; } } while (0)
        S2_LOAD(0, am, an); S2_LOAD(1, bm, bn); S2_LOAD(2, cm, cn); S2_LOAD(3, dm, dn);
        S2_STORE(0, am, an);
        S2_LOAD(4, am, an);
        lds_barrier();
#define S2_STEP(c, M_, N_) do { \
            if ((c) + 1 < nch) S2_STORE(((c) + 1) & 1, M_, N_); \
            S2_LOAD((c) + 5, M_, N_); \
            if (w < 4) { GAS bf16* scp = SC + ((size_t)(cidx0 + (c)) * 64 + rq * 16 + 4 * fq) * 64 + 16 * w + fr; \
                _Pragma("unroll") for (int r = 0; r < 4; ++r) scp[r * 64] = (bf16)f2bf(sD[r]); \
                const LAS bf16* Mt = MT + ((c) & 1) * 64 * CP; const LAS float* Nc = NB + ((c) & 1) * 1024; \
                f32x4 acc; _Pragma("unroll") for (int r = 0; r < 4; ++r) acc[r] = Nc[(4 * fq + r) * 64 + 16 * w + fr]; \
                _Pragma("unroll") for (int ks = 0; ks < 2; ++ks) { const bf16x8 bm_ = frag(Mt, w, ks, lane); \
                    acc = mma16(frag(SH, 0, ks, lane), bm_, acc); acc = mma16(frag(SL, 0, ks, lane), bm_, acc); } \
                sD = acc; } \
            lds_barrier(); \
            S2_SPLIT(); \
            lds_barrier(); } while (0)
        for (int c = 0; c < nch; c += 4) {
            S2_STEP(c, bm, bn); if (c + 1 >= nch) break;
            S2_STEP(c + 1, cm, cn); if (c + 2 >= nch) break;
            S2_STEP(c + 2, dm, dn); if (c + 3 >= nch) break;
            S2_STEP(c + 3, am, an);
        }
#undef S2_STEP
#undef S2_LOAD
#undef S2_STORE
#undef S2_SPLIT
        if (w < 4) { GAS float* so = (GAS float*)out_ + (samp ? O_WKVS + ((((size_t)l * BS + b) * NH + h) * HD + rq * 16 + 4 * fq) * HD : O_WKVP + ((((size_t)l * BP + b) * NH + h) * HD + rq * 16 + 4 * fq) * HD) + 16 * w + fr;
#pragma unroll
            for (int r = 0; r < 4; ++r) so[r * 64] = sD[r]; }
    }
}

__device__ __forceinline__ void phase_scan3(Frame& F, int l) {
    const kptr_t ka = kargs(); const int lane = lane_id_asm(), tid = F.wave * 64 + lane; (void)ka;
    unsigned char* const ws_ = launder_s(F.ws);
    LAS bf16* QH = launder_l((LAS bf16*)(F.lds + RING_OFF)); LAS bf16* SCB = QH + 64 * CP; LAS float* YF = (LAS float*)(QH + 2 * 64 * CP); constexpr int YP = 68;
    const GAS bf16* RKV = (const GAS bf16*)(ws_ + WS_RKV); const GAS bf16* SC = (const GAS bf16*)(ws_ + WS_HB); const GAS bf16* GG = (const GAS bf16*)(ws_ + WS_GG); const GAS float* BON = (const GAS float*)(ws_ + WS_LL);
    GAS bf16* ARWKV = (GAS bf16*)(ws_ + WS_ARWKV);
    const GAS float* lnw = (const GAS float*)(INP(17) + (size_t)l * DC); const GAS float* lnb = (const GAS float*)(INP(18) + (size_t)l * DC);
    const int w = F.wave, G = F.G, tok = tid >> 3, sg = tid & 7, tm = w >> 1, tn0 = (w & 1) * 2, fr = lane & 15, fq = lane >> 4;
    v4u pqh, psc, py0, pv, pg; float pbon;
#define S3_LOAD(ci) do { int m0_, h_; chunk_coords((ci), m0_, h_); const size_t m_ = (size_t)(m0_ + tok); const int col_ = h_ * 64 + sg * 8; \
        pqh = *(const GAS v4u*)(RKV + m_ * 3072 + 1024 + col_); psc = *(const GAS v4u*)(SC + ((size_t)(ci) * 64 + tok) * 64 + sg * 8); \
        py0 = *(const GAS v4u*)(RKV + m_ * 3072 + col_); pv = *(const GAS v4u*)(RKV + m_ * 3072 + 2048 + col_); pg = *(const GAS v4u*)(GG + m_ * DC + col_); pbon = BON[m_ * NH + h_]; } while (0)
    if ((int)blockIdx.x < NCHUNK) S3_LOAD((int)blockIdx.x);
    for (int cidx = (int)blockIdx.x; cidx < NCHUNK; cidx += G) {
        int m0, h; chunk_coords(cidx, m0, h);
        const size_t m = (size_t)(m0 + tok); const int col = h * 64 + sg * 8;
        *(LAS v4u*)(QH + tok * CP + sg * 8) = pqh; *(LAS v4u*)(SCB + tok * CP + sg * 8) = psc;
        const v4u y0w = py0, vw = pv, gw = pg; const float bon = pbon;
        lds_barrier();
        if (cidx + G < NCHUNK) S3_LOAD(cidx + G);
        {   bf16x8 a_[2];
#pragma unroll
            for (int ks = 0; ks < 2; ++ks) a_[ks] = frag(QH, tm, ks, lane);
#pragma unroll
            for (int q = 0; q < 2; ++q) { const int tn = tn0 + q; f32x4 acc = {0.f, 0.f, 0.f, 0.f};
#pragma unroll
                for (int ks = 0; ks < 2; ++ks) acc = mma16(frag(SCB, tn, ks, lane), a_[ks], acc);
                *(LAS f32x4*)(YF + (16 * tm + fr) * YP + 16 * tn + 4 * fq) = acc; }
        }
        lds_barrier();
        {   float y[8], y0[8], vv[8], g[8], ov[8]; unpack8(y0w, y0); unpack8(vw, vv); unpack8(gw, g);
            const f32x4 ya = *(const LAS f32x4*)(YF + tok * YP + sg * 8), yb = *(const LAS f32x4*)(YF + tok * YP + sg * 8 + 4);
            y[0] = ya[0] + y0[0]; y[1] = ya[1] + y0[1]; y[2] = ya[2] + y0[2]; y[3] = ya[3] + y0[3]; y[4] = yb[0] + y0[4]; y[5] = yb[1] + y0[5]; y[6] = yb[2] + y0[6]; y[7] = yb[3] + y0[7];
            float s_ = 0.f;
#pragma unroll
            for (int j = 0; j < 8; ++j) s_ += y[j];
            const float mean = sum8(s_) * (1.f / 64.f); float qv = 0.f;
#pragma unroll
            for (int j = 0; j < 8; ++j) { y[j] -= mean; qv += y[j] * y[j]; }
            const float rstd = __builtin_amdgcn_rsqf(sum8(qv) * (1.f / 64.f) + GN_EPS);
#pragma unroll
            for (int j = 0; j < 8; ++j) ov[j] = (y[j] * rstd * lnw[col + j] + lnb[col + j] + bon * vv[j]) * g[j];
            *(GAS v4u*)(ARWKV + m * DC + col) = pack8(ov);
        }
        lds_barrier();
    }
#undef S3_LOAD
}

constexpr int NPH = 13;
constexpr int NSTEPS = 1 + NL * NPH + 1;
__global__ void __launch_bounds__(NWAVES * 64, 2) trunk_fwd(Args args) {
    extern __shared__ __attribute__((aligned(16))) unsigned char lds[];
    Frame F;
    F.lds = (LAS unsigned char*)lds;
    F.wave = __builtin_amdgcn_readfirstlane((int)threadIdx.x >> 6);
    F.G = gridDim.x; { const int bx = blockIdx.x; F.vcu = launder_si((F.G % 8 == 0) ? (bx % 8) * (F.G / 8) + bx / 8 : bx); }
    F.out = args.out; F.ws = args.ws;
    volatile LAS unsigned* MISC = (volatile LAS unsigned*)(F.lds + MISC_OFF);
    for (int u = threadIdx.x; u < (LDS_BYTES - LDSCTL_OFF) / 4; u += NWAVES * 64) ((LAS unsigned*)(F.lds + LDSCTL_OFF))[u] = 0u;
    __syncthreads();
    const int lo = args.st_lo, hi = args.st_hi;
    const bool use_bar = (hi - lo) > 1;
    unsigned* barw = (unsigned*)(F.ws + WS_CTL) + CW_BAR;
    XcdBarrier bar; bar.bar = barw; bar.x = 0; bar.st = nullptr; bar.wave = F.wave;
    if (use_bar) bar = xcd_barrier_post(barw, MISC + 8, F.wave);
#define IN(k) (lo <= (k) && (k) < hi)
#define SEAM(k) do { if (IN(k) && IN((k) + 1)) xcd_barrier(bar); } while (0)
    PG8_LAS unsigned char* ring = F.lds + RING_OFF;
    const int bx = (int)blockIdx.x;

    if (IN(0)) { phase_prologue(F); } SEAM(0);
#define WSL const int l = launder_si(lq); unsigned char* ws = launder_s(F.ws); bf16* HB = (bf16*)(ws + WS_HB); bf16* PU = (bf16*)(ws + WS_PU); bf16* Z = (bf16*)(ws + WS_RKV); (void)HB; (void)PU; (void)Z
    for (int lq = 0; lq < NL; ++lq) {
        const int s0 = 1 + lq * NPH;
        if (IN(s0 + 0)) phase_norm(F, launder_si(lq), 0);
        SEAM(s0 + 0);
        if (IN(s0 + 1)) { WSL; pg8::Gemm g{HB, (const bf16*)(ws + WS_WIN + l * SZ_WIN), MA, DIN, D}; pg8::Order S; S.init(M / 256, DIN / 256, F.G, bx, D, 13, OFF_R / 256);
            pg8::EpiBf16 E{(GAS bf16*)PU, DIN, 0}; pg8::gemm_phase<pg8::EpiBf16, pg8::Order, true, true>(ring, g, S, E, F.wave); }
        SEAM(s0 + 1);
        if (IN(s0 + 2)) phase_mix(F, launder_si(lq));
        SEAM(s0 + 2);
        if (IN(s0 + 3)) { WSL; const kptr_t ka = kargs(); pg8::Gemm g{(const bf16*)(ws + WS_LL), (const bf16*)(ws + WS_WLORA + l * SZ_WLORA), M, 3072, 256}; pg8::Order S; S.init(M / 256, 12, F.G, bx, 256);
            pg8::EpiLora E{(GAS float*)(ws + WS_WD), (GAS bf16*)(ws + WS_AA), (GAS bf16*)(ws + WS_GG), (const GAS float*)(INP(9) + (size_t)l * DC), (const GAS float*)(INP(11) + (size_t)l * DC)};
            pg8::gemm_phase<pg8::EpiLora, pg8::Order, true, true>(ring, g, S, E, F.wave); }
        SEAM(s0 + 3);
        if (IN(s0 + 4)) phase_scan1(F, launder_si(lq));
        SEAM(s0 + 4);
        if (IN(s0 + 5)) phase_scan2(F, launder_si(lq));
        SEAM(s0 + 5);
        if (IN(s0 + 6)) phase_scan3(F, launder_si(lq));
        SEAM(s0 + 6);
        if (IN(s0 + 7)) { WSL; pg8::Gemm g{(const bf16*)(ws + WS_ACONV), (const bf16*)(ws + WS_WOC + l * SZ_WOC), M, D, DC}; pg8::Order S; S.init(MP / 256, D / 256, F.G, bx, DC, (MS / 256) * (D / 256) * 4, 0, 4, 4, 0);
            pg8::EpiGate E{(GAS bf16*)Z, (const GAS bf16*)(PU + OFF_GC), DIN, 0, (GAS bf16*)(ws + WS_WD), MP}; pg8::gemm_phase<pg8::EpiGate, pg8::Order, true, true>(ring, g, S, E, F.wave); }
        if (IN(s0 + 7)) { WSL; pg8::Gemm g{(const bf16*)(ws + WS_ARWKV), (const bf16*)(ws + WS_WOR + l * SZ_WOC), M, D, DC}; pg8::Order S; S.init(MP / 256, D / 256, F.G, bx, DC, (MS / 256) * (D / 256) * 4, 0, 4, 4, F.G / 2);
            pg8::EpiGate E{(GAS bf16*)Z, (const GAS bf16*)(PU + OFF_GR), DIN, 1, (GAS bf16*)(ws + WS_AA), MP}; pg8::gemm_phase<pg8::EpiGate, pg8::Order, true, true>(ring, g, S, E, F.wave); }
        SEAM(s0 + 7);
        if (IN(s0 + 8)) phase_zred(F);
        SEAM(s0 + 8);
        if (IN(s0 + 9)) { WSL; pg8::Gemm g{Z, (const bf16*)(ws + WS_WO + l * SZ_WO), M, D, D}; pg8::Order S; S.init(MP / 256, D / 256, F.G, bx, D, (MS / 256) * (D / 256) * 8, 0, 8);
            GAS bf16* XB = (GAS bf16*)launder_s(F.out); pg8::EpiRes E{XB, XB, D, (GAS bf16*)(ws + WS_WD), MP}; pg8::gemm_phase<pg8::EpiRes, pg8::Order, true, true>(ring, g, S, E, F.wave); }
        SEAM(s0 + 9);
        if (IN(s0 + 10)) phase_norm(F, launder_si(lq), 1);
        SEAM(s0 + 10);
        if (IN(s0 + 11)) { WSL; pg8::Gemm g{HB, (const bf16*)(ws + WS_WUP + l * SZ_WUP), M, DFF, D}; pg8::Order S; S.init(M / 256, DFF / 256, F.G, bx, D);
            pg8::EpiBf16 E{(GAS bf16*)PU, DFF, 1}; pg8::gemm_phase<pg8::EpiBf16, pg8::Order, true, true>(ring, g, S, E, F.wave); }
        SEAM(s0 + 11);
        if (IN(s0 + 12)) { WSL; pg8::Gemm g{PU, (const bf16*)(ws + WS_WDN + l * SZ_WUP), M, D, DFF}; pg8::Order S; S.init(MP / 256, D / 256, F.G, bx, DFF, (MS / 256) * (D / 256) * 8, 0, 8);
            GAS bf16* XB = (GAS bf16*)launder_s(F.out); GAS bf16* XO = (l == NL - 1) ? (GAS bf16*)(ws + WS_RKV) : XB;
            pg8::EpiRes E{XB, XO, D, (GAS bf16*)(ws + WS_WD), MP}; pg8::gemm_phase<pg8::EpiRes, pg8::Order, true, true>(ring, g, S, E, F.wave); }
        SEAM(s0 + 12);
    }
    { const int lo2 = launder_si(lo), hi2 = launder_si(hi); if (lo2 <= NSTEPS - 1 && NSTEPS - 1 < hi2) phase_norm(F, 0, 2); }
#undef IN
#undef SEAM
}

extern "C" void kernel_launch(void* const* d_in, const int* in_sizes, int n_in, void* d_out, int out_size, void* d_ws, size_t ws_size, hipStream_t stream) {
    static int grid = 0;
    if (grid == 0) {
        if (n_in != 26 || (size_t)out_size != O_END || ws_size < WS_END) { fprintf(stderr, "kernel_launch: shape mismatch n_in %d out %d ws %zu (need %zu)\n", n_in, out_size, ws_size, (size_t)WS_END); grid = -1; return; }
        int dev = 0, cus = 0, per_cu = 0;
        if (hipGetDevice(&dev) != hipSuccess || hipDeviceGetAttribute(&cus, hipDeviceAttributeMultiprocessorCount, dev) != hipSuccess) { grid = -1; return; }
        if (hipFuncSetAttribute((const void*)trunk_fwd, hipFuncAttributeMaxDynamicSharedMemorySize, LDS_BYTES) != hipSuccess) { fprintf(stderr, "kernel_launch: hipFuncSetAttribute failed\n"); grid = -1; return; }
        if (hipOccupancyMaxActiveBlocksPerMultiprocessor(&per_cu, (const void*)trunk_fwd, NWAVES * 64, LDS_BYTES) != hipSuccess || per_cu < 1)
            fprintf(stderr, "kernel_launch: occupancy query reports %d workgroups per CU\n", per_cu);
        (void)hipGetLastError();
        grid = cus;
    }
    if (grid < 0) return;
    if (hipMemsetAsync((char*)d_ws + WS_CTL, 0, CTL_ZERO_BYTES, stream) != hipSuccess) return;
    Args a{};
    for (int i = 0; i < 26; ++i) a.in[i] = (const float*)d_in[i];
    a.out = (float*)d_out; a.ws = (unsigned char*)d_ws;
#if MK_ONE_LAUNCH
    a.st_lo = 0; a.st_hi = NSTEPS;
    hipLaunchKernelGGL(trunk_fwd, dim3(grid), dim3(NWAVES * 64), LDS_BYTES, stream, a);
#else
    for (int s = 0; s < NSTEPS; ++s) {
        a.st_lo = s; a.st_hi = s + 1;
        hipLaunchKernelGGL(trunk_fwd, dim3(grid), dim3(NWAVES * 64), LDS_BYTES, stream, a);
    }
#endif
}
```

Measured before the change: 9.681 ms.

## Fuse LoRA GEMM and token shift into scan, drop phase and barrier work

Removes the standalone LoRA GEMM phase and computes the decay and ICL-rate LoRA outputs inside scan1 with per-chunk MFMA, applying token shift on the fly from projected columns. The mix phase shrinks from 9 to 5 column groups, and the output gate LoRA moves into scan3 as an LDS MFMA. It also swaps tanhf for an exp-based form, replaces per-token wave reductions with LDS row sums, zero-fills masked tiles, and simplifies the grid barrier to spin on a single global generation counter while dropping the prologue seam. These changes cut one grid-wide barrier per layer and several workspace round trips, at the cost of more per-chunk work in the scan and a riskier barrier protocol.

```diff
diff --git a/kernel.hip b/kernel.hip
--- a/kernel.hip
+++ b/kernel.hip
@@ -102,49 +102,6 @@
                     w.z = cvt_pk_bf16(bf_lo(x.z) + v1[0], bf_hi(x.z) + v1[1]); w.w = cvt_pk_bf16(bf_lo(x.w) + v1[2], bf_hi(x.w) + v1[3]);
                     *(PG8_GAS u32x4*)(Xout + (size_t)(row0 + ai * HALF + m * 16) * ldc + col0 + bj * HALF) = w; }
             asm volatile("" ::: "memory"); }
-    }
-};
-struct EpiLora {
-    static constexpr bool PERM = false, AFTER_DRAIN = false;
-    PG8_GAS float* WD; PG8_GAS bf16_t* AA; PG8_GAS bf16_t* GG; const PG8_GAS float* w0; const PG8_GAS float* a0;
-    __device__ __forceinline__ void operator()(const f32x4 (&acc)[2][2][4][2], const Unit& u, int wr, int wc, int fr, int fq) const {
-        { const int l_ = lane_id_asm(); fr = l_ & 15; fq = l_ >> 4; }
-        const int t = u.pn >> 2, row0 = u.pm * BM + wr * 64 + fr, col0 = (u.pn & 3) * BM + wc * 32 + 4 * fq;
-        if (t == 2) {
-#pragma unroll
-            for (int ai = 0; ai < 2; ++ai)
-#pragma unroll
-                for (int m = 0; m < 4; ++m) { PG8_GAS bf16_t* rp = GG + (size_t)(row0 + ai * HALF + m * 16) * 1024 + col0;
-#pragma unroll
-                    for (int bj = 0; bj < 2; ++bj)
-#pragma unroll
-                        for (int n = 0; n < 2; ++n) { const f32x4 v = acc[ai][bj][m][n]; u32x2 w; w.x = cvt_pk_bf16(v[0], v[1]); w.y = cvt_pk_bf16(v[2], v[3]); *(PG8_GAS u32x2*)(rp + bj * HALF + n * 16) = w; } }
-        } else if (t == 1) {
-#pragma unroll
-            for (int bj = 0; bj < 2; ++bj)
-#pragma unroll
-                for (int n = 0; n < 2; ++n) { const f32x4 bv = *(const PG8_GAS f32x4*)(a0 + col0 + bj * HALF + n * 16);
-#pragma unroll
-                    for (int ai = 0; ai < 2; ++ai)
-#pragma unroll
-                        for (int m = 0; m < 4; ++m) { f32x4 v = acc[ai][bj][m][n] + bv;
-#pragma unroll
-                            for (int j = 0; j < 4; ++j) v[j] = sigmoidf_(v[j]);
-                            u32x2 w; w.x = cvt_pk_bf16(v[0], v[1]); w.y = cvt_pk_bf16(v[2], v[3]);
-                            *(PG8_GAS u32x2*)(AA + (size_t)(row0 + ai * HALF + m * 16) * 1024 + col0 + bj * HALF + n * 16) = w; } }
-        } else {
-#pragma unroll
-            for (int bj = 0; bj < 2; ++bj)
-#pragma unroll
-                for (int n = 0; n < 2; ++n) { const f32x4 bv = *(const PG8_GAS f32x4*)(w0 + col0 + bj * HALF + n * 16);
-#pragma unroll
-                    for (int ai = 0; ai < 2; ++ai)
-#pragma unroll
-                        for (int m = 0; m < 4; ++m) { f32x4 v = acc[ai][bj][m][n] + bv;
-#pragma unroll
-                            for (int j = 0; j < 4; ++j) v[j] = -0.60653065971263342f * sigmoidf_(v[j]);
-                            *(PG8_GAS f32x4*)(WD + (size_t)(row0 + ai * HALF + m * 16) * 1024 + col0 + bj * HALF + n * 16) = v; } }
-        }
     }
 };
 struct EpiGate {
@@ -404,10 +361,9 @@
             if (og + 1u == (tg + 1u) * nx) xb_add(&bar[XB_TOPGEN], 1u);
             else XB_SPIN(xb_ld(&bar[XB_TOPGEN]) == tg, bar);
             __builtin_amdgcn_fence(__ATOMIC_ACQUIRE, "agent");
-            xb_add(&bar[XB_XGEN(bx)], 1u);
             asm volatile("s_waitcnt vmcnt(0)" ::: "memory");
         } else {
-            XB_SPIN(xb_ld(&bar[XB_XGEN(bx)]) == gen, bar);
+            XB_SPIN(xb_ld(&bar[XB_TOPGEN]) == gen, bar);
             __builtin_amdgcn_fence(__ATOMIC_ACQUIRE, "agent");
             asm volatile("s_waitcnt vmcnt(0)" ::: "memory");
         }
@@ -429,6 +385,11 @@
 __device__ __forceinline__ int launder_si(int v) { asm volatile("" : "+s"(v)); return v; }
 __device__ __forceinline__ int launder_v(int v) { asm volatile("" : "+v"(v)); return v; }
 __device__ __forceinline__ void lds_barrier() { asm volatile("s_waitcnt lgkmcnt(0)" ::: "memory"); __builtin_amdgcn_s_barrier(); asm volatile("" ::: "memory"); }
+__device__ __forceinline__ unsigned ldg_u16(const GAS void* sbase, unsigned voff) { return *(const GAS unsigned short*)((const GAS char*)sbase + voff); }
+__device__ __forceinline__ float ldg_f32(const GAS void* sbase, unsigned voff) { return *(const GAS float*)((const GAS char*)sbase + voff); }
+__device__ __forceinline__ v4u ldg_v4(const GAS void* sbase, unsigned voff) { return *(const GAS v4u*)((const GAS char*)sbase + voff); }
+__device__ __forceinline__ void stg_v2(GAS void* sbase, unsigned voff, v2u v) { *(GAS v2u*)((GAS char*)sbase + voff) = v; }
+__device__ __forceinline__ void stg_v4(GAS void* sbase, unsigned voff, v4u v) { *(GAS v4u*)((GAS char*)sbase + voff) = v; }
 template <int CTRL> __device__ __forceinline__ float dppf(float v) { return __builtin_bit_cast(float, __builtin_amdgcn_mov_dpp(__builtin_bit_cast(int, v), CTRL, 0xf, 0xf, true)); }
 __device__ __forceinline__ float wave_sum(float v) {
     v += dppf<0xB1>(v); v += dppf<0x4E>(v); v += dppf<0x141>(v); v += dppf<0x140>(v);
@@ -565,9 +526,9 @@
     const GAS bf16* P = (const GAS bf16*)(ws_ + WS_PU);
     GAS bf16* ACONV = (GAS bf16*)(ws_ + WS_ACONV); GAS bf16* RKV = (GAS bf16*)(ws_ + WS_RKV); GAS bf16* LL = (GAS bf16*)(ws_ + WS_LL);
     const GAS float* mu = (const GAS float*)(INP(7) + (size_t)l * DSHIFT); const GAS float* cw = (const GAS float*)(INP(8) + (size_t)l * 3 * DC);
-    constexpr int NITEM = (M / 8) * 9;
+    constexpr int NITEM = (M / 8) * 5;
     for (int it = gw; it < NITEM; it += NGW) {
-        const int tb = it / 9, ch = it - tb * 9, m0 = tb * 8;
+        const int tb = it / 5, c5 = it - tb * 5, ch = (c5 < 2) ? c5 : c5 + 4, m0 = tb * 8;
         int b, t0, T; bool samp;
         if (m0 < MP) { b = m0 >> 12; t0 = m0 & (TP - 1); T = TP; samp = false; } else { const int ms = m0 - MP; b = ms >> 6; t0 = ms & (TS - 1); T = TS; samp = true; }
         const GAS bf16* p0 = P + (size_t)m0 * DIN;
@@ -625,7 +586,7 @@
                     else { const int q = cl - 3072;
                         if (q < 64) {
 #pragma unroll
-                            for (int j = 0; j < 8; ++j) mx[j] = tanhf(mx[j]);
+                            for (int j = 0; j < 8; ++j) mx[j] = 1.0f - 2.0f * __builtin_amdgcn_rcpf(1.0f + __expf(2.0f * mx[j]));
                         } else if (q >= 128) {
 #pragma unroll
                             for (int j = 0; j < 8; ++j) mx[j] = sigmoidf_(mx[j]);
@@ -688,45 +649,82 @@
     LAS float* XF = launder_l((LAS float*)(B0 + L_XF)); LAS float* LD = launder_l((LAS float*)(B0 + L_LD)); LAS float* WC = LD + 1024; LAS float* GT = WC + 64;
     LAS bf16* ACCT = AKK;
     LAS bf16* TBt = (LAS bf16*)(GT + 512);
-    GAS bf16* RKV = (GAS bf16*)(ws_ + WS_RKV); GAS float* WD = (GAS float*)(ws_ + WS_WD); GAS bf16* AA = (GAS bf16*)(ws_ + WS_AA); GAS float* BON = (GAS float*)(ws_ + WS_LL);
-    const GAS float* k_k = (const GAS float*)(INP(14) + (size_t)l * DC); const GAS float* k_a = (const GAS float*)(INP(15) + (size_t)l * DC); const GAS float* r_k = (const GAS float*)(INP(16) + (size_t)l * DC);
+    GAS bf16* RKV = (GAS bf16*)(ws_ + WS_RKV); const GAS bf16* PJ = (const GAS bf16*)(ws_ + WS_PU); GAS float* WD = (GAS float*)(ws_ + WS_WD); GAS bf16* AA = (GAS bf16*)(ws_ + WS_AA); GAS float* BON = (GAS float*)(ws_ + WS_GG);
+    const GAS bf16* LL = (const GAS bf16*)(ws_ + WS_LL); const GAS bf16* WL = (const GAS bf16*)(ws_ + WS_WLORA + (size_t)l * SZ_WLORA);
+    LAS float* STW = XF; LAS float* STA = launder_l((LAS float*)(B0 + L_LB));
+    LAS float* BIAS = launder_l((LAS float*)(F.lds + LDSCTL_OFF + 1024));
+    const GAS float* k_k = (const GAS float*)(INP(14) + (size_t)l * DC); const GAS float* k_a = (const GAS float*)(INP(15) + (size_t)l * DC); const GAS float* r_k = (const GAS float*)(INP(16) + (size_t)l * DC); const GAS float* mu_ = (const GAS float*)(INP(7) + (size_t)l * DSHIFT);
     const int w = F.wave, G = F.G;
     const int tm = w >> 1, tn0 = (w & 1) * 2;
 #define STAGE_LANE const int lane = launder_v(lane0), fr = lane & 15, fq = lane >> 4, tid = w * 64 + lane; (void)fr; (void)fq; (void)tid
     { const int lane = launder_v(lane0); for (int i = w * 64 + lane; i < 64 * TBP * 2 / 4; i += NWAVES * 64) ((LAS unsigned*)TBt)[i] = 0u; }
-    unsigned rvw[8], kvw[8], vvw[8], avw[8]; float lwv[8];
+    { const int lane = launder_v(lane0); const int i4 = (w * 64 + lane) * 4; const GAS float* src = (i4 < 1024) ? (const GAS float*)(INP(9) + (size_t)l * DC) + i4 : (const GAS float*)(INP(11) + (size_t)l * DC) + (i4 - 1024);
+      *(LAS f32x4*)(BIAS + i4) = *(const GAS f32x4*)src; }
+    unsigned rvw[8], kvw[8], vvw[8], rpw, kpw;
+    v4u lfa[2], lfw[8];
+#define LORA_LOAD(ci) do { const int lane = launder_v(lane0), fr_ = lane & 15, fq_ = lane >> 4; int m0_, h_; chunk_coords((ci), m0_, h_); const int mat_ = w >> 2, tb_ = w & 3; \
+        const GAS bf16* lp_ = LL + (size_t)(m0_ + 16 * tb_) * 256 + mat_ * 64; const GAS bf16* wp_ = WL + (size_t)(mat_ * 1024 + h_ * 64) * 256 + mat_ * 64; const unsigned vo_ = (unsigned)(fr_ * 256 + 8 * fq_) * 2u; \
+        _Pragma("unroll") for (int ks = 0; ks < 2; ++ks) { lfa[ks] = ldg_v4(lp_ + 32 * ks, vo_); \
+            _Pragma("unroll") for (int cb = 0; cb < 4; ++cb) lfw[cb * 2 + ks] = ldg_v4(wp_ + 32 * ks, vo_ + (unsigned)(cb * 16 * 256 * 2)); } } while (0)
+#define LORA_COMPUTE(ci) do { const int lane = launder_v(lane0), fr_ = lane & 15, fq_ = lane >> 4; int m0_, h_; chunk_coords((ci), m0_, h_); const int mat_ = w >> 2, tb_ = w & 3; (void)m0_; \
+        const LAS float* bp_ = BIAS + mat_ * 1024 + h_ * 64 + 4 * fq_; LAS float* st_ = (mat_ ? STA : STW) + (16 * tb_ + fr_) * XP + 4 * fq_; const float sc_ = mat_ ? 1.0f : -0.60653065971263342f; \
+        _Pragma("unroll") for (int cb = 0; cb < 4; ++cb) { f32x4 acc_ = {0.f, 0.f, 0.f, 0.f}; \
+            _Pragma("unroll") for (int ks = 0; ks < 2; ++ks) acc_ = mma16(__builtin_bit_cast(bf16x8, lfw[cb * 2 + ks]), __builtin_bit_cast(bf16x8, lfa[ks]), acc_);     \
+            const f32x4 bv_ = *(const LAS f32x4*)(bp_ + 16 * cb); \
+            _Pragma("unroll") for (int j = 0; j < 4; ++j) acc_[j] = sc_ * pg8::sigmoidf_(acc_[j] + bv_[j]); \
+            *(LAS f32x4*)(st_ + 16 * cb) = acc_; } } while (0)
 #define SCAN1_LOAD(ci) do { const int lane = launder_v(lane0); int m0_, h_; chunk_coords((ci), m0_, h_); \
-        const GAS bf16* rp = RKV + (size_t)(m0_ + 8 * w) * 3072 + h_ * 64; const GAS float* wp = WD + (size_t)(m0_ + 8 * w) * DC + h_ * 64; const GAS bf16* ap = AA + (size_t)(m0_ + 8 * w) * DC + h_ * 64; \
+        const GAS bf16* vp_ = RKV + (size_t)(m0_ + 8 * w) * 3072 + 2048 + h_ * 64; const GAS bf16* pp_ = PJ + (size_t)(m0_ + 8 * w) * DIN + OFF_R + h_ * 64; \
+        const bool samp_ = (ci) >= BP * NH * 64; const bool first_ = (w == 0) && (samp_ || ((ci) & 63) == 0);              \
+        const GAS bf16* pv_ = first_ ? PJ + (size_t)(M + (((ci) - BP * NH * 64) >> 4)) * DIN + OFF_R + h_ * 64 : pp_ - DIN;     \
+        const unsigned vo_ = (unsigned)lane * 2u; \
+        if (first_ && !samp_) { rpw = 0u; kpw = 0u; } else { rpw = ldg_u16(pv_, vo_); kpw = ldg_u16(pv_ + 1024, vo_); } \
         _Pragma("unroll") for (int i = 0; i < 8; ++i) { \
-            rvw[i] = rp[i * 3072 + lane]; kvw[i] = rp[i * 3072 + 1024 + lane]; vvw[i] = rp[i * 3072 + 2048 + lane]; lwv[i] = wp[i * DC + lane]; avw[i] = ap[i * DC + lane]; } } while (0)
+            const unsigned vi_ = vo_ + (unsigned)(i * DIN * 2); rvw[i] = ldg_u16(pp_, vi_); kvw[i] = ldg_u16(pp_ + 1024, vi_); vvw[i] = ldg_u16(vp_, vo_ + (unsigned)(i * 3072 * 2)); } } while (0)
+    LORA_LOAD((int)blockIdx.x); SCAN1_LOAD((int)blockIdx.x);
+    lds_barrier();
+    LORA_COMPUTE((int)blockIdx.x);
+    lds_barrier();
     for (int cidx = (int)blockIdx.x; cidx < NCHUNK; cidx += G) {
         int m0, h; chunk_coords(cidx, m0, h);
-        if (cidx == (int)blockIdx.x) SCAN1_LOAD(cidx);
-        float khv[8], bhv[8], rv[8], kv[8], vv[8], av[8];
-#pragma unroll
-        for (int i = 0; i < 8; ++i) { rv[i] = __builtin_bit_cast(float, rvw[i] << 16); kv[i] = __builtin_bit_cast(float, kvw[i] << 16); vv[i] = __builtin_bit_cast(float, vvw[i] << 16); av[i] = __builtin_bit_cast(float, avw[i] << 16); }
+        float khv[8], bhv[8], rv[8], kv[8], vv[8], av[8], lwv[8];
+#pragma unroll
+        for (int i = 0; i < 8; ++i) { rv[i] = __builtin_bit_cast(float, rvw[i] << 16); kv[i] = __builtin_bit_cast(float, kvw[i] << 16); vv[i] = __builtin_bit_cast(float, vvw[i] << 16); }
+        float rprev = __builtin_bit_cast(float, rpw << 16), kprev = __builtin_bit_cast(float, kpw << 16);
+        { const int lane = launder_v(lane0);
+#pragma unroll
+          for (int i = 0; i < 8; ++i) { lwv[i] = STW[(8 * w + i) * XP + lane]; av[i] = STA[(8 * w + i) * XP + lane]; } }
         {   STAGE_LANE; const int col = h * 64 + lane;
+        const unsigned vo4 = (unsigned)lane * 4u; const float kkc = ldg_f32(k_k + h * 64, vo4), kac = ldg_f32(k_a + h * 64, vo4), rkc = ldg_f32(r_k + h * 64, vo4), mur = ldg_f32(mu_ + h * 64, vo4), muk = ldg_f32(mu_ + 1024 + h * 64, vo4); (void)col;
+#pragma unroll
+        for (int i = 0; i < 8; ++i) { const float rc = rv[i], kc = kv[i]; rv[i] = rc + mur * (rprev - rc); kv[i] = kc + muk * (kprev - kc); rprev = rc; kprev = kc; }
         float pre[8]; { float run = 0.f;
 #pragma unroll
             for (int i = 0; i < 8; ++i) { run += lwv[i]; pre[i] = run; }
             GT[w * 64 + lane] = run; }
+        float kkrv[8], kpv[8];
+        { LAS float* S1 = STW + 8 * w * XP + lane; LAS float* S2 = STA + 8 * w * XP + lane;
+#pragma unroll
+          for (int i = 0; i < 8; ++i) { kkrv[i] = kv[i] * kkc; kpv[i] = kv[i] * (1.0f + (av[i] - 1.0f) * kac); S1[i * XP] = kkrv[i] * kkrv[i]; S2[i * XP] = rv[i] * kpv[i] * rkc; } }
         lds_barrier();
         float offs = 0.f, tot = 0.f;
 #pragma unroll
-        for (int g = 0; g < 8; ++g) { const float x = GT[g * 64 + lane]; tot += x; offs += (g < w) ? x : 0.f; }
-        const float kkc = k_k[col], kac = k_a[col], rkc = r_k[col]; float bonv = 0.f;
+        for (int g = 0; g < 8; ++g) { const float x = GT[g * 64 + lane]; const float sel = (g < w) ? 1.f : 0.f; tot += x; offs = fmaf(x, sel, offs); }
+        float t1, t2;
+        { const LAS float* S1 = STW + (8 * w + (lane >> 3)) * XP + 8 * (lane & 7); const LAS float* S2 = STA + (8 * w + (lane >> 3)) * XP + 8 * (lane & 7);
+          const f32x4 a0 = *(const LAS f32x4*)S1, a1 = *(const LAS f32x4*)(S1 + 4), b0 = *(const LAS f32x4*)S2, b1 = *(const LAS f32x4*)(S2 + 4);
+          t1 = sum8(((a0[0] + a0[1]) + (a0[2] + a0[3])) + ((a1[0] + a1[1]) + (a1[2] + a1[3]))); t2 = sum8(((b0[0] + b0[1]) + (b0[2] + b0[3])) + ((b1[0] + b1[1]) + (b1[2] + b1[3]))); }
+        if ((lane & 7) == 0) BON[(size_t)(m0 + 8 * w + (lane >> 3)) * NH + h] = t2;
+        const float etot = __expf(tot);
 #pragma unroll
         for (int i = 0; i < 8; ++i) { const int t = 8 * w + i;
-            const float kkr = kv[i] * kkc, ss = wave_sum(kkr * kkr), kk = kkr * __builtin_amdgcn_rsqf(fmaxf(ss, 1e-24f));
-            const float kp = kv[i] * (1.0f + (av[i] - 1.0f) * kac), bb = kk * av[i];
-            const float bon = wave_sum(rv[i] * kp * rkc);
-            bonv = (lane == i) ? bon : bonv;
-            const float cs = offs + pre[i], e_in = __expf(cs), e_ng = __builtin_amdgcn_rcpf(e_in), e_ex = __expf(cs - lwv[i]), e_h = __expf(tot - cs);
+            const float ss = __builtin_bit_cast(float, __builtin_amdgcn_readlane(__builtin_bit_cast(int, t1), 8 * i)), kk = kkrv[i] * __builtin_amdgcn_rsqf(fmaxf(ss, 1e-24f));
+            const float kp = kpv[i], bb = kk * av[i];
+            const float cs = offs + pre[i], e_in = __expf(cs), e_ng = __builtin_amdgcn_rcpf(e_in), e_ex = __expf(cs - lwv[i]), e_h = etot * e_ng;
             QK[t * CP + lane] = (bf16)f2bf(kk * e_ex); RT[t * CP + lane] = (bf16)f2bf(rv[i] * e_in); KT[t * CP + lane] = (bf16)f2bf(kp * e_ng); BT[t * CP + lane] = (bf16)f2bf(bb * e_ng);
             khv[i] = kp * e_h; bhv[i] = bb * e_h; }
         { STAGE_LANE; *(LAS v4u*)(KHT + lane * CP + 8 * w) = pack8(khv); *(LAS v4u*)(BHT + lane * CP + 8 * w) = pack8(bhv); *(LAS v4u*)(VT + lane * CP + 8 * w) = pack8(vv); }
-        if (w == 0) WC[lane] = __expf(tot);
-        if (lane < 8) BON[(size_t)(m0 + 8 * w + lane) * NH + h] = bonv;
+        if (w == 0) WC[lane] = etot;
         }
         if (cidx + G < NCHUNK) SCAN1_LOAD(cidx + G);
         lds_barrier();
@@ -735,17 +733,24 @@
             for (int ks = 0; ks < 2; ++ks) { aq[ks] = frag(QK, tm, ks, lane); ar[ks] = frag(RT, tm, ks, lane); }
 #pragma unroll
             for (int q = 0; q < 2; ++q) { const int tn = tn0 + q;
+                const int t = 16 * tm + fr, s0 = 16 * tn + 4 * fq;
+                if (tn > tm) {
+                    const v2u z2 = {0u, 0u};
+                    *(LAS v2u*)(AKK + t * CP + s0) = z2; *(LAS v2u*)(ARK + t * CP + s0) = z2; *(LAS v2u*)(ARB + t * CP + s0) = z2; *(LAS v2u*)(LB + t * CP + s0) = z2;
+                    continue; }
                 f32x4 aL = {0.f, 0.f, 0.f, 0.f}, aKK = aL, aRK = aL, aRB = aL;
 #pragma unroll
                 for (int ks = 0; ks < 2; ++ks) { const bf16x8 bb = frag(BT, tn, ks, lane), bk = frag(KT, tn, ks, lane);
                     aL = mma16(bb, aq[ks], aL); aKK = mma16(bk, aq[ks], aKK); aRK = mma16(bk, ar[ks], aRK); aRB = mma16(bb, ar[ks], aRB); }
-                const int t = 16 * tm + fr, s0 = 16 * tn + 4 * fq;
-                f32x4 mL, mKK, mRK, mRB, mD;
-#pragma unroll
-                for (int r = 0; r < 4; ++r) { const int sI = s0 + r; const bool lt = sI < t, le = sI <= t;
-                    mKK[r] = lt ? aKK[r] : 0.f; mRK[r] = le ? aRK[r] : 0.f; mRB[r] = le ? aRB[r] : 0.f; mL[r] = (tn < tm) ? aL[r] : 0.f; mD[r] = lt ? aL[r] : 0.f; }
-                *(LAS v2u*)(AKK + t * CP + s0) = pack4(mKK); *(LAS v2u*)(ARK + t * CP + s0) = pack4(mRK); *(LAS v2u*)(ARB + t * CP + s0) = pack4(mRB); *(LAS v2u*)(LB + t * CP + s0) = pack4(mL);
-                if (tn == tm) *(LAS f32x4*)(LD + (tm * 16 + fr) * 16 + 4 * fq) = mD; }
+                if (tn < tm) {
+                    *(LAS v2u*)(AKK + t * CP + s0) = pack4(aKK); *(LAS v2u*)(ARK + t * CP + s0) = pack4(aRK); *(LAS v2u*)(ARB + t * CP + s0) = pack4(aRB); *(LAS v2u*)(LB + t * CP + s0) = pack4(aL);
+                } else {
+                    f32x4 mKK, mRK, mRB, mD;
+#pragma unroll
+                    for (int r = 0; r < 4; ++r) { const int sI = s0 + r; const bool lt = sI < t, le = sI <= t;
+                        mKK[r] = lt ? aKK[r] : 0.f; mRK[r] = le ? aRK[r] : 0.f; mRB[r] = le ? aRB[r] : 0.f; mD[r] = lt ? aL[r] : 0.f; }
+                    *(LAS v2u*)(AKK + t * CP + s0) = pack4(mKK); *(LAS v2u*)(ARK + t * CP + s0) = pack4(mRK); *(LAS v2u*)(ARB + t * CP + s0) = pack4(mRB); *(LAS v2u*)(LB + t * CP + s0) = (v2u){0u, 0u};
+                    *(LAS f32x4*)(LD + (tm * 16 + fr) * 16 + 4 * fq) = mD; } }
         }
         lds_barrier();
         {   STAGE_LANE; bf16x8 a_[2];
@@ -771,6 +776,7 @@
                 for (int t = 0; t < 16; ++t) TBt[(bb * 16 + t) * TBP + cc] = (bf16)f2bf(x[t]); }
         }
         lds_barrier();
+        if (cidx + G < NCHUNK) LORA_LOAD(cidx + G);
         {   STAGE_LANE; unsigned zz = 0u; asm volatile("" : "+v"(zz));
             for (int i = lane; i < 16 * CP * 2 / 16; i += 64) ((LAS v4u*)(PT + 16 * w * CP))[i] = (v4u){zz, zz, zz, zz};
             if (lane < 32) *(LAS v4u*)(ACCT + (16 * w + (lane >> 1)) * ATP + 16 + 8 * (lane & 1)) = (v4u){zz, zz, zz, zz}; asm volatile("" ::: "memory");
@@ -794,6 +800,7 @@
             }
         }
         lds_barrier();
+        if (cidx + G < NCHUNK) LORA_COMPUTE(cidx + G);
         {   STAGE_LANE; bf16x8 aRK[2], aRB[2], aPT[2], aVT[2], aU0[2];
 #pragma unroll
             for (int ks = 0; ks < 2; ++ks) { aRK[ks] = frag(ARK, tm, ks, lane); aRB[ks] = frag(ARB, tm, ks, lane); aPT[ks] = frag(PT, tm, ks, lane); aVT[ks] = frag(VT, tm, ks, lane); aU0[ks] = frag(U0T, tm, ks, lane); }
@@ -803,18 +810,21 @@
 #pragma unroll
                 for (int ks = 0; ks < 2; ++ks) { const bf16x8 bVT = frag(VT, tn, ks, lane), bU0 = frag(U0T, tn, ks, lane), bPT = frag(PT, tn, ks, lane), bBH = frag(BHT, tn, ks, lane), bKH = frag(KHT, tn, ks, lane);
                     y0a = mma16(bVT, aRK[ks], y0a); y0b = mma16(bU0, aRB[ks], y0b); qh = mma16(bPT, aRB[ks], qh); mc = mma16(aPT[ks], bBH, mc); nca = mma16(bKH, aVT[ks], nca); ncb = mma16(bBH, aU0[ks], ncb); }
-                const int row = 16 * tm + fr, c0 = 16 * tn + 4 * fq; const size_t mrow = (size_t)(m0 + row);
-                *(GAS v2u*)(RKV + mrow * 3072 + h * 64 + c0) = pack4(y0a - y0b);
+                const int row = 16 * tm + fr, c0 = 16 * tn + 4 * fq;
+                GAS bf16* ob_ = RKV + (size_t)(m0 + 16 * tm) * 3072 + h * 64 + 16 * tn; const unsigned vo3_ = (unsigned)(fr * 3072 + 4 * fq) * 2u;
+                stg_v2(ob_, vo3_, pack4(y0a - y0b));
                 { const v2u rt = *(const LAS v2u*)(RT + row * CP + c0); const f32x4 rtf = {bf_lo(rt.x), bf_hi(rt.x), bf_lo(rt.y), bf_hi(rt.y)};
-                  *(GAS v2u*)(RKV + mrow * 3072 + 1024 + h * 64 + c0) = pack4(rtf - qh); }
+                  stg_v2(ob_ + 1024, vo3_, pack4(rtf - qh)); }
                 { const int jj = 16 * tn + fr, i0m = 16 * tm + 4 * fq; const float wc = WC[jj]; f32x4 d;
 #pragma unroll
-                  for (int r = 0; r < 4; ++r) d[r] = ((i0m + r == jj) ? wc : 0.f) - mc[r];
-                  *(GAS v2u*)((GAS bf16*)WD + (size_t)(m0 + jj) * 2048 + h * 128 + i0m) = pack4(d); }
-                *(GAS v2u*)(AA + mrow * DC + h * 64 + c0) = pack4(nca - ncb); }
+                  for (int r = 0; r < 4; ++r) d[r] = ((tm == tn && 4 * fq + r == fr) ? wc : 0.f) - mc[r];
+                  stg_v2((GAS bf16*)WD + (size_t)(m0 + 16 * tn) * 2048 + h * 128 + 16 * tm, (unsigned)(fr * 2048 + 4 * fq) * 2u, pack4(d)); }
+                stg_v2(AA + (size_t)(m0 + 16 * tm) * DC + h * 64 + 16 * tn, (unsigned)(fr * DC + 4 * fq) * 2u, pack4(nca - ncb)); }
         }
         lds_barrier();
     }
+#undef LORA_LOAD
+#undef LORA_COMPUTE
 }
 
 __device__ __forceinline__ void phase_scan2(Frame& F, int l) {
@@ -828,7 +838,7 @@
     const int G = F.G, w = F.wave, fr = lane & 15, fq = lane >> 4;
     const int mrow = tid >> 3, mc8 = (tid & 7) * 8;
     constexpr int NPI = BP * NH * 4, NSI = BS * NH * 4;
-    for (int item = (int)blockIdx.x; item < NPI + NSI; item += G) {
+    for (int item = F.vcu; item < NPI + NSI; item += G) {
         const bool samp = item >= NPI; const int q = samp ? item - NPI : item, seq = q >> 2, rq = q & 3, b = seq >> 4, h = seq & 15;
         const int nch = samp ? 1 : TP / 64, cidx0 = samp ? BP * NH * 64 + seq : seq * 64, m0 = samp ? MP + b * TS : b * TP;
         f32x4 sD = {0.f, 0.f, 0.f, 0.f};
@@ -882,20 +892,26 @@
     const kptr_t ka = kargs(); const int lane = lane_id_asm(), tid = F.wave * 64 + lane; (void)ka;
     unsigned char* const ws_ = launder_s(F.ws);
     LAS bf16* QH = launder_l((LAS bf16*)(F.lds + RING_OFF)); LAS bf16* SCB = QH + 64 * CP; LAS float* YF = (LAS float*)(QH + 2 * 64 * CP); constexpr int YP = 68;
-    const GAS bf16* RKV = (const GAS bf16*)(ws_ + WS_RKV); const GAS bf16* SC = (const GAS bf16*)(ws_ + WS_HB); const GAS bf16* GG = (const GAS bf16*)(ws_ + WS_GG); const GAS float* BON = (const GAS float*)(ws_ + WS_LL);
+    const GAS bf16* RKV = (const GAS bf16*)(ws_ + WS_RKV); const GAS bf16* SC = (const GAS bf16*)(ws_ + WS_HB); const GAS float* BON = (const GAS float*)(ws_ + WS_GG);
+    const GAS bf16* LL = (const GAS bf16*)(ws_ + WS_LL); const GAS bf16* WL = (const GAS bf16*)(ws_ + WS_WLORA + (size_t)l * SZ_WLORA);
+    constexpr int GP = 136; LAS bf16* XG = (LAS bf16*)(YF + 64 * 68); LAS bf16* WG = XG + 64 * GP; LAS float* GF = (LAS float*)(WG + 64 * GP);
     GAS bf16* ARWKV = (GAS bf16*)(ws_ + WS_ARWKV);
     const GAS float* lnw = (const GAS float*)(INP(17) + (size_t)l * DC); const GAS float* lnb = (const GAS float*)(INP(18) + (size_t)l * DC);
     const int w = F.wave, G = F.G, tok = tid >> 3, sg = tid & 7, tm = w >> 1, tn0 = (w & 1) * 2, fr = lane & 15, fq = lane >> 4;
-    v4u pqh, psc, py0, pv, pg; float pbon;
+    v4u pqh, psc, py0, pv, pl0, pl1, pw0, pw1; float pbon;
 #define S3_LOAD(ci) do { int m0_, h_; chunk_coords((ci), m0_, h_); const size_t m_ = (size_t)(m0_ + tok); const int col_ = h_ * 64 + sg * 8; \
         pqh = *(const GAS v4u*)(RKV + m_ * 3072 + 1024 + col_); psc = *(const GAS v4u*)(SC + ((size_t)(ci) * 64 + tok) * 64 + sg * 8); \
-        py0 = *(const GAS v4u*)(RKV + m_ * 3072 + col_); pv = *(const GAS v4u*)(RKV + m_ * 3072 + 2048 + col_); pg = *(const GAS v4u*)(GG + m_ * DC + col_); pbon = BON[m_ * NH + h_]; } while (0)
+        py0 = *(const GAS v4u*)(RKV + m_ * 3072 + col_); pv = *(const GAS v4u*)(RKV + m_ * 3072 + 2048 + col_); pbon = BON[m_ * NH + h_]; \
+        { const int r0_ = tid >> 4, k8_ = (tid & 15) * 8; const GAS bf16* lp_ = LL + (size_t)(m0_ + r0_) * 256 + 128 + k8_; const GAS bf16* wp_ = WL + (size_t)(2048 + h_ * 64 + r0_) * 256 + 128 + k8_; \
+          pl0 = *(const GAS v4u*)lp_; pl1 = *(const GAS v4u*)(lp_ + 32 * 256); pw0 = *(const GAS v4u*)wp_; pw1 = *(const GAS v4u*)(wp_ + 32 * 256); } } while (0)
     if ((int)blockIdx.x < NCHUNK) S3_LOAD((int)blockIdx.x);
     for (int cidx = (int)blockIdx.x; cidx < NCHUNK; cidx += G) {
         int m0, h; chunk_coords(cidx, m0, h);
         const size_t m = (size_t)(m0 + tok); const int col = h * 64 + sg * 8;
         *(LAS v4u*)(QH + tok * CP + sg * 8) = pqh; *(LAS v4u*)(SCB + tok * CP + sg * 8) = psc;
-        const v4u y0w = py0, vw = pv, gw = pg; const float bon = pbon;
+        { const int r0 = tid >> 4, k8 = (tid & 15) * 8; *(LAS v4u*)(XG + r0 * GP + k8) = pl0; *(LAS v4u*)(XG + (r0 + 32) * GP + k8) = pl1; *(LAS v4u*)(WG + r0 * GP + k8) = pw0; *(LAS v4u*)(WG + (r0 + 32) * GP + k8) = pw1; }
+        const v4u y0w = py0, vw = pv; const float bon = pbon;
+        const f32x4 lw0 = *(const GAS f32x4*)(lnw + col), lw1 = *(const GAS f32x4*)(lnw + col + 4), lb0 = *(const GAS f32x4*)(lnb + col), lb1 = *(const GAS f32x4*)(lnb + col + 4);
         lds_barrier();
         if (cidx + G < NCHUNK) S3_LOAD(cidx + G);
         {   bf16x8 a_[2];
@@ -906,9 +922,18 @@
 #pragma unroll
                 for (int ks = 0; ks < 2; ++ks) acc = mma16(frag(SCB, tn, ks, lane), a_[ks], acc);
                 *(LAS f32x4*)(YF + (16 * tm + fr) * YP + 16 * tn + 4 * fq) = acc; }
+            bf16x8 x_[4];
+#pragma unroll
+            for (int ks = 0; ks < 4; ++ks) x_[ks] = *(const LAS bf16x8*)(XG + (16 * tm + fr) * GP + 32 * ks + 8 * fq);
+#pragma unroll
+            for (int q = 0; q < 2; ++q) { const int tn = tn0 + q; f32x4 acc = {0.f, 0.f, 0.f, 0.f};
+#pragma unroll
+                for (int ks = 0; ks < 4; ++ks) acc = mma16(*(const LAS bf16x8*)(WG + (16 * tn + fr) * GP + 32 * ks + 8 * fq), x_[ks], acc);
+                *(LAS f32x4*)(GF + (16 * tm + fr) * YP + 16 * tn + 4 * fq) = acc; }
         }
         lds_barrier();
-        {   float y[8], y0[8], vv[8], g[8], ov[8]; unpack8(y0w, y0); unpack8(vw, vv); unpack8(gw, g);
+        {   float y[8], y0[8], vv[8], g[8], ov[8]; unpack8(y0w, y0); unpack8(vw, vv);
+            { const f32x4 ga = *(const LAS f32x4*)(GF + tok * YP + sg * 8), gb = *(const LAS f32x4*)(GF + tok * YP + sg * 8 + 4); g[0] = ga[0]; g[1] = ga[1]; g[2] = ga[2]; g[3] = ga[3]; g[4] = gb[0]; g[5] = gb[1]; g[6] = gb[2]; g[7] = gb[3]; }
             const f32x4 ya = *(const LAS f32x4*)(YF + tok * YP + sg * 8), yb = *(const LAS f32x4*)(YF + tok * YP + sg * 8 + 4);
             y[0] = ya[0] + y0[0]; y[1] = ya[1] + y0[1]; y[2] = ya[2] + y0[2]; y[3] = ya[3] + y0[3]; y[4] = yb[0] + y0[4]; y[5] = yb[1] + y0[5]; y[6] = yb[2] + y0[6]; y[7] = yb[3] + y0[7];
             float s_ = 0.f;
@@ -919,7 +944,7 @@
             for (int j = 0; j < 8; ++j) { y[j] -= mean; qv += y[j] * y[j]; }
             const float rstd = __builtin_amdgcn_rsqf(sum8(qv) * (1.f / 64.f) + GN_EPS);
 #pragma unroll
-            for (int j = 0; j < 8; ++j) ov[j] = (y[j] * rstd * lnw[col + j] + lnb[col + j] + bon * vv[j]) * g[j];
+            for (int j = 0; j < 8; ++j) { const float lw_ = (j < 4) ? lw0[j & 3] : lw1[j & 3], lb_ = (j < 4) ? lb0[j & 3] : lb1[j & 3]; ov[j] = (y[j] * rstd * lw_ + lb_ + bon * vv[j]) * g[j]; }
             *(GAS v4u*)(ARWKV + m * DC + col) = pack8(ov);
         }
         lds_barrier();
@@ -927,7 +952,7 @@
 #undef S3_LOAD
 }
 
-constexpr int NPH = 13;
+constexpr int NPH = 12;
 constexpr int NSTEPS = 1 + NL * NPH + 1;
 __global__ void __launch_bounds__(NWAVES * 64, 2) trunk_fwd(Args args) {
     extern __shared__ __attribute__((aligned(16))) unsigned char lds[];
@@ -949,7 +974,7 @@
     PG8_LAS unsigned char* ring = F.lds + RING_OFF;
     const int bx = (int)blockIdx.x;
 
-    if (IN(0)) { phase_prologue(F); } SEAM(0);
+    if (IN(0)) { phase_prologue(F); }
 #define WSL const int l = launder_si(lq); unsigned char* ws = launder_s(F.ws); bf16* HB = (bf16*)(ws + WS_HB); bf16* PU = (bf16*)(ws + WS_PU); bf16* Z = (bf16*)(ws + WS_RKV); (void)HB; (void)PU; (void)Z
     for (int lq = 0; lq < NL; ++lq) {
         const int s0 = 1 + lq * NPH;
@@ -960,35 +985,31 @@
         SEAM(s0 + 1);
         if (IN(s0 + 2)) phase_mix(F, launder_si(lq));
         SEAM(s0 + 2);
-        if (IN(s0 + 3)) { WSL; const kptr_t ka = kargs(); pg8::Gemm g{(const bf16*)(ws + WS_LL), (const bf16*)(ws + WS_WLORA + l * SZ_WLORA), M, 3072, 256}; pg8::Order S; S.init(M / 256, 12, F.G, bx, 256);
-            pg8::EpiLora E{(GAS float*)(ws + WS_WD), (GAS bf16*)(ws + WS_AA), (GAS bf16*)(ws + WS_GG), (const GAS float*)(INP(9) + (size_t)l * DC), (const GAS float*)(INP(11) + (size_t)l * DC)};
-            pg8::gemm_phase<pg8::EpiLora, pg8::Order, true, true>(ring, g, S, E, F.wave); }
+        if (IN(s0 + 3)) phase_scan1(F, launder_si(lq));
         SEAM(s0 + 3);
-        if (IN(s0 + 4)) phase_scan1(F, launder_si(lq));
+        if (IN(s0 + 4)) phase_scan2(F, launder_si(lq));
         SEAM(s0 + 4);
-        if (IN(s0 + 5)) phase_scan2(F, launder_si(lq));
+        if (IN(s0 + 5)) phase_scan3(F, launder_si(lq));
         SEAM(s0 + 5);
-        if (IN(s0 + 6)) phase_scan3(F, launder_si(lq));
+        if (IN(s0 + 6)) { WSL; pg8::Gemm g{(const bf16*)(ws + WS_ACONV), (const bf16*)(ws + WS_WOC + l * SZ_WOC), M, D, DC}; pg8::Order S; S.init(MP / 256, D / 256, F.G, bx, DC, (MS / 256) * (D / 256) * 4, 0, 4, 4, 0);
+            pg8::EpiGate E{(GAS bf16*)Z, (const GAS bf16*)(PU + OFF_GC), DIN, 0, (GAS bf16*)(ws + WS_WD), MP}; pg8::gemm_phase<pg8::EpiGate, pg8::Order, true, true>(ring, g, S, E, F.wave); }
+        if (IN(s0 + 6)) { WSL; pg8::Gemm g{(const bf16*)(ws + WS_ARWKV), (const bf16*)(ws + WS_WOR + l * SZ_WOC), M, D, DC}; pg8::Order S; S.init(MP / 256, D / 256, F.G, bx, DC, (MS / 256) * (D / 256) * 4, 0, 4, 4, F.G / 2);
+            pg8::EpiGate E{(GAS bf16*)Z, (const GAS bf16*)(PU + OFF_GR), DIN, 1, (GAS bf16*)(ws + WS_AA), MP}; pg8::gemm_phase<pg8::EpiGate, pg8::Order, true, true>(ring, g, S, E, F.wave); }
         SEAM(s0 + 6);
-        if (IN(s0 + 7)) { WSL; pg8::Gemm g{(const bf16*)(ws + WS_ACONV), (const bf16*)(ws + WS_WOC + l * SZ_WOC), M, D, DC}; pg8::Order S; S.init(MP / 256, D / 256, F.G, bx, DC, (MS / 256) * (D / 256) * 4, 0, 4, 4, 0);
-            pg8::EpiGate E{(GAS bf16*)Z, (const GAS bf16*)(PU + OFF_GC), DIN, 0, (GAS bf16*)(ws + WS_WD), MP}; pg8::gemm_phase<pg8::EpiGate, pg8::Order, true, true>(ring, g, S, E, F.wave); }
-        if (IN(s0 + 7)) { WSL; pg8::Gemm g{(const bf16*)(ws + WS_ARWKV), (const bf16*)(ws + WS_WOR + l * SZ_WOC), M, D, DC}; pg8::Order S; S.init(MP / 256, D / 256, F.G, bx, DC, (MS / 256) * (D / 256) * 4, 0, 4, 4, F.G / 2);
-            pg8::EpiGate E{(GAS bf16*)Z, (const GAS bf16*)(PU + OFF_GR), DIN, 1, (GAS bf16*)(ws + WS_AA), MP}; pg8::gemm_phase<pg8::EpiGate, pg8::Order, true, true>(ring, g, S, E, F.wave); }
+        if (IN(s0 + 7)) phase_zred(F);
         SEAM(s0 + 7);
-        if (IN(s0 + 8)) phase_zred(F);
+        if (IN(s0 + 8)) { WSL; pg8::Gemm g{Z, (const bf16*)(ws + WS_WO + l * SZ_WO), M, D, D}; pg8::Order S; S.init(MP / 256, D / 256, F.G, bx, D, (MS / 256) * (D / 256) * 8, 0, 8);
+            GAS bf16* XB = (GAS bf16*)launder_s(F.out); pg8::EpiRes E{XB, XB, D, (GAS bf16*)(ws + WS_WD), MP}; pg8::gemm_phase<pg8::EpiRes, pg8::Order, true, true>(ring, g, S, E, F.wave); }
         SEAM(s0 + 8);
-        if (IN(s0 + 9)) { WSL; pg8::Gemm g{Z, (const bf16*)(ws + WS_WO + l * SZ_WO), M, D, D}; pg8::Order S; S.init(MP / 256, D / 256, F.G, bx, D, (MS / 256) * (D / 256) * 8, 0, 8);
-            GAS bf16* XB = (GAS bf16*)launder_s(F.out); pg8::EpiRes E{XB, XB, D, (GAS bf16*)(ws + WS_WD), MP}; pg8::gemm_phase<pg8::EpiRes, pg8::Order, true, true>(ring, g, S, E, F.wave); }
+        if (IN(s0 + 9)) phase_norm(F, launder_si(lq), 1);
         SEAM(s0 + 9);
-        if (IN(s0 + 10)) phase_norm(F, launder_si(lq), 1);
+        if (IN(s0 + 10)) { WSL; pg8::Gemm g{HB, (const bf16*)(ws + WS_WUP + l * SZ_WUP), M, DFF, D}; pg8::Order S; S.init(M / 256, DFF / 256, F.G, bx, D);
+            pg8::EpiBf16 E{(GAS bf16*)PU, DFF, 1}; pg8::gemm_phase<pg8::EpiBf16, pg8::Order, true, true>(ring, g, S, E, F.wave); }
         SEAM(s0 + 10);
-        if (IN(s0 + 11)) { WSL; pg8::Gemm g{HB, (const bf16*)(ws + WS_WUP + l * SZ_WUP), M, DFF, D}; pg8::Order S; S.init(M / 256, DFF / 256, F.G, bx, D);
-            pg8::EpiBf16 E{(GAS bf16*)PU, DFF, 1}; pg8::gemm_phase<pg8::EpiBf16, pg8::Order, true, true>(ring, g, S, E, F.wave); }
-        SEAM(s0 + 11);
-        if (IN(s0 + 12)) { WSL; pg8::Gemm g{PU, (const bf16*)(ws + WS_WDN + l * SZ_WUP), M, D, DFF}; pg8::Order S; S.init(MP / 256, D / 256, F.G, bx, DFF, (MS / 256) * (D / 256) * 8, 0, 8);
+        if (IN(s0 + 11)) { WSL; pg8::Gemm g{PU, (const bf16*)(ws + WS_WDN + l * SZ_WUP), M, D, DFF}; pg8::Order S; S.init(MP / 256, D / 256, F.G, bx, DFF, (MS / 256) * (D / 256) * 8, 0, 8);
             GAS bf16* XB = (GAS bf16*)launder_s(F.out); GAS bf16* XO = (l == NL - 1) ? (GAS bf16*)(ws + WS_RKV) : XB;
             pg8::EpiRes E{XB, XO, D, (GAS bf16*)(ws + WS_WD), MP}; pg8::gemm_phase<pg8::EpiRes, pg8::Order, true, true>(ring, g, S, E, F.wave); }
-        SEAM(s0 + 12);
+        SEAM(s0 + 11);
     }
     { const int lo2 = launder_si(lo), hi2 = launder_si(hi); if (lo2 <= NSTEPS - 1 && NSTEPS - 1 < hi2) phase_norm(F, 0, 2); }
 #undef IN
```

After: 9.413 ms. 1.03x faster.
